# Performance work log

Measured on AMD Instinct MI355X. Metric: run time of the kernel, lower is better.

## Reference

```python
"""One inference step of a hybrid decoder trunk (DEPTH layers, parallel head groups, Hymba style).

Each layer: x + W_out [ gMLP_chunk(h) * silu(z_A) ,  NSA(h) * silu(z_B) ],  h = RMSNorm(x),
with ONE combined input projection whose columns feed both head groups. Final RMSNorm.
  * head group A (D_A = 512 channels, 8 groups of 64): chunked spatial-gating MLP,
    u * (tril(W_s) v + b) inside 128-position chunks aligned to absolute positions.
  * head group B (8 query heads x 64, 2 KV heads per branch): native sparse attention with
    compressed-block, selected-block (top-16 gathered blocks of 64) and sliding-window (512)
    branches, each with its own K/V projection, combined by sigmoid gates.

Inputs:
  x_prompt (BATCH, SEQ, D_MODEL), x_sample (DEC_BATCH, DEC_SEQ, D_MODEL)
  cache_kv (DEPTH, N_PHYS, PAGE_SIZE, 4, N_KV, HEAD_DIM)  paged rows [cmp_k raw, cmp_v raw, slc_k rotated, slc_v]
  state_win (DEPTH, DEC_BATCH, WIN_BUF, 2, N_KV, HEAD_DIM)  last WIN_BUF = min(WINDOW, PAST_LEN) window-branch [k rotated, v]
  page_table (DEC_BATCH, N_PAGES) int32
  weights (see setup_inputs)
Outputs (tuple):
  y_prompt (BATCH, SEQ, D_MODEL)
  y_sample (DEC_BATCH, DEC_SEQ, D_MODEL)
  new_kv_prompt (DEPTH, BATCH, SEQ, 4, N_KV, HEAD_DIM)
  new_win_prompt (DEPTH, BATCH, WIN_BUF, 2, N_KV, HEAD_DIM)
  new_kv_sample (DEPTH, DEC_BATCH, DEC_SEQ, 4, N_KV, HEAD_DIM)
  new_win_sample (DEPTH, DEC_BATCH, WIN_BUF, 2, N_KV, HEAD_DIM)
  new_chunk_v_sample (DEPTH, DEC_BATCH, DEC_SEQ, D_A)  normalised v rows of the open gMLP chunk
"""
import jax, jax.numpy as jnp
from jax import lax
import numpy as np

D_MODEL = 1024
BATCH = 8
SEQ = 2048
DEPTH = 1
DEC_BATCH = 32
DEC_SEQ = 8
PAST_LEN = 16384
PAGE_SIZE = 128

HEAD_DIM = 64
D_MIX = D_MODEL
D_A = D_MIX // 2
A_GROUPS = D_A // HEAD_DIM
CHUNK = 128
N_HEADS = (D_MIX - D_A) // HEAD_DIM
D_B = N_HEADS * HEAD_DIM
N_KV = 2
GQA = N_HEADS // N_KV
KV_COLS = N_KV * HEAD_DIM
CMP_BLOCK = 32
CMP_STRIDE = 16
CMP_RATIO = CMP_BLOCK // CMP_STRIDE
CMP_HIDDEN = 128
SLC_BLOCK = 64
TOP_N = 16
WINDOW = 512
ROPE_THETA = 10000.0
EPS = 1e-6
Q_BLOCK = 64
WIN_QBLOCK = 128
SCALE = HEAD_DIM ** -0.5
NEG = -1e30
FORCE = 1e9
D_IN = 3 * D_A + D_B + 6 * KV_COLS + 3 * N_HEADS + D_B


def rmsnorm(x, g):
    xf = x.astype(jnp.float32)
    y = xf * lax.rsqrt(jnp.mean(xf * xf, axis=-1, keepdims=True) + EPS)
    return y.astype(x.dtype) * g


def layernorm(x, g, b):
    xf = x.astype(jnp.float32)
    mu = jnp.mean(xf, axis=-1, keepdims=True)
    var = jnp.mean(jnp.square(xf - mu), axis=-1, keepdims=True)
    return ((xf - mu) * lax.rsqrt(var + EPS)).astype(x.dtype) * g + b


def rope(x, pos):
    half = HEAD_DIM // 2
    inv = ROPE_THETA ** (-jnp.arange(half, dtype=jnp.float32) / half)
    ang = pos.astype(jnp.float32)[:, None] * inv
    shape = (pos.shape[0],) + (1,) * (x.ndim - 3) + (half,)
    cos = jnp.cos(ang).reshape(shape)
    sin = jnp.sin(ang).reshape(shape)
    xf = x.astype(jnp.float32)
    x1, x2 = xf[..., :half], xf[..., half:]
    return jnp.concatenate([x1 * cos - x2 * sin, x2 * cos + x1 * sin], axis=-1).astype(x.dtype)


def masked_softmax(s, mask):
    s = jnp.where(mask, s.astype(jnp.float32), NEG)
    e = jnp.where(mask, jnp.exp(s - jnp.max(s, axis=-1, keepdims=True)), 0.0)
    return e / jnp.maximum(jnp.sum(e, axis=-1, keepdims=True), 1.0)


def project(x, norm_g, w_in):
    B, T, _ = x.shape
    p = rmsnorm(x, norm_g) @ w_in
    cuts = np.cumsum([D_A, D_A, D_A, D_B, 6 * KV_COLS, 3 * N_HEADS]).tolist()
    u, v, z_a, q, kv, g, z_b = jnp.split(p, cuts, axis=-1)
    return (jax.nn.gelu(u), jax.nn.gelu(v), z_a,
            q.reshape(B, T, N_KV, GQA, HEAD_DIM),
            kv.reshape(B, T, 6, N_KV, HEAD_DIM),
            jax.nn.sigmoid(g.reshape(B, T, N_KV, GQA, 3)), z_b)


def chunk_gmlp(u, v, ln_g, ln_b, w_s, b_s):
    B, T, _ = v.shape
    v = layernorm(v, ln_g, ln_b)
    n_c = -(-T // CHUNK)
    vp = jnp.pad(v, ((0, 0), (0, n_c * CHUNK - T), (0, 0))).reshape(B, n_c, CHUNK, A_GROUPS, HEAD_DIM)
    w = w_s * jnp.tril(jnp.ones((CHUNK, CHUNK), w_s.dtype))
    mixed = jnp.einsum('gts,bcsgd->bctgd', w, vp) + b_s.T[None, None, :, :, None]
    mixed = mixed.reshape(B, n_c * CHUNK, D_A)[:, :T]
    return u * mixed, v


def compress(k_raw, pe, w1, b1, w2, n_cmp):
    B = k_raw.shape[0]
    n_seg = n_cmp + CMP_RATIO - 1
    seg = k_raw[:, :n_seg * CMP_STRIDE].reshape(B, n_seg, CMP_STRIDE, N_KV, HEAD_DIM)
    seg = seg.transpose(0, 1, 3, 2, 4).reshape(B, n_seg, N_KV, CMP_STRIDE * HEAD_DIM)
    w1r = w1.reshape(CMP_RATIO, CMP_STRIDE * HEAD_DIM, CMP_HIDDEN)
    pe_r = pe.reshape(CMP_RATIO, CMP_STRIDE * HEAD_DIM)
    part = jnp.einsum('bnhx,rxk->bnhrk', seg, w1r) + jnp.einsum('rx,rxk->rk', pe_r, w1r)
    acc = b1
    for r in range(CMP_RATIO):
        acc = acc + part[:, r:r + n_cmp, :, r]
    return jax.nn.gelu(acc) @ w2


def cmp_attend(q, kc, vc, tq):
    n_cmp = kc.shape[1]
    s = jnp.einsum('bthgd,bnhd->bhgtn', q, kc) * SCALE
    end = jnp.arange(n_cmp) * CMP_STRIDE + CMP_BLOCK - 1
    p = masked_softmax(s, end[None, :] <= tq[:, None])
    return jnp.einsum('bhgtn,bnhd->bthgd', p.astype(vc.dtype), vc), p


def select_blocks(p, tq, n_cmp, n_slc):
    i = jnp.arange(n_cmp)[:, None]
    j = jnp.arange(n_slc)[None, :]
    start = i * CMP_STRIDE
    overlap = ((start <= j * SLC_BLOCK + SLC_BLOCK - 1) & (start + CMP_BLOCK - 1 >= j * SLC_BLOCK)).astype(jnp.float32)
    imp = jnp.einsum('bhgtn,nj->bhtj', p, overlap)
    tb = (tq // SLC_BLOCK)[:, None]
    valid = j * SLC_BLOCK <= tq[:, None]
    forced = (j == 0) | (j == tb) | (j == tb - 1)
    score = jnp.where(forced, FORCE, jnp.where(valid, imp, NEG))
    _, sel = lax.top_k(score, min(TOP_N, n_slc))
    return sel


def sel_attend(q, kb, vb, kpos, tq):
    B, T = q.shape[:2]
    kb = kb.reshape(B, N_KV, T, -1, HEAD_DIM)
    vb = vb.reshape(B, N_KV, T, -1, HEAD_DIM)
    kpos = kpos.reshape(B, N_KV, T, -1)
    s = jnp.einsum('bthgd,bhtkd->bhgtk', q, kb) * SCALE
    p = masked_softmax(s, (kpos <= tq[None, None, :, None])[:, :, None])
    return jnp.einsum('bhgtk,bhtkd->bthgd', p.astype(vb.dtype), vb)


def win_attend(q, k, v, tq, kpos):
    s = jnp.einsum('bthgd,bkhd->bhgtk', q, k) * SCALE
    dist = tq[:, None] - kpos[None, :]
    mask = (dist >= 0) & (dist < WINDOW) & (kpos[None, :] >= 0)
    p = masked_softmax(s, mask)
    return jnp.einsum('bhgtk,bkhd->bthgd', p.astype(v.dtype), v)


def combine(g, o_cmp, o_slc, o_win):
    B, T = g.shape[:2]
    o = g[..., 0:1] * o_cmp + g[..., 1:2] * o_slc + g[..., 2:3] * o_win
    return o.reshape(B, T, D_B)


def merge(a, z_a, b, z_b, w_out):
    return jnp.concatenate([a * jax.nn.silu(z_a), b * jax.nn.silu(z_b)], axis=-1) @ w_out


def nsa_prompt(q, kv, g, pe, w1, b1, w2, win_buf):
    B, T = q.shape[:2]
    tq = jnp.arange(T)
    kc, vc, ks, vs, kw, vw = (kv[:, :, i] for i in range(6))
    qr, ks, kw = rope(q, tq), rope(ks, tq), rope(kw, tq)
    n_cmp = (T - CMP_BLOCK) // CMP_STRIDE + 1
    kcmp = compress(kc, pe[0], w1[0], b1[0], w2[0], n_cmp)
    vcmp = compress(vc, pe[1], w1[1], b1[1], w2[1], n_cmp)
    o_cmp, p = cmp_attend(q, kcmp, vcmp, tq)
    n_slc = -(-T // SLC_BLOCK)
    sel = select_blocks(p, tq, n_cmp, n_slc)
    ks_blk = ks.reshape(B, n_slc, SLC_BLOCK, N_KV, HEAD_DIM)
    vs_blk = vs.reshape(B, n_slc, SLC_BLOCK, N_KV, HEAD_DIM)
    bi = jnp.arange(B)[:, None, None, None]
    hi = jnp.arange(N_KV)[None, :, None, None]
    nq = T // Q_BLOCK

    def sel_block(args):
        qb, selb, tb = args
        kb = ks_blk[bi, selb, :, hi]
        vb = vs_blk[bi, selb, :, hi]
        kpos = selb[..., None] * SLC_BLOCK + jnp.arange(SLC_BLOCK)
        return sel_attend(qb, kb, vb, kpos, tb)

    o_slc = lax.map(sel_block, (qr.reshape(B, nq, Q_BLOCK, N_KV, GQA, HEAD_DIM).swapaxes(0, 1),
                                sel.reshape(B, N_KV, nq, Q_BLOCK, -1).transpose(2, 0, 1, 3, 4),
                                tq.reshape(nq, Q_BLOCK)))
    o_slc = o_slc.swapaxes(0, 1).reshape(B, T, N_KV, GQA, HEAD_DIM)
    kvw = jnp.stack([kw, vw], axis=2)
    kvw_pad = jnp.pad(kvw, ((0, 0), (WINDOW, 0), (0, 0), (0, 0), (0, 0)))
    nb = T // WIN_QBLOCK

    def win_block(args):
        qb, b0 = args
        kvb = lax.dynamic_slice_in_dim(kvw_pad, b0, WIN_QBLOCK + WINDOW, axis=1)
        tb = b0 + jnp.arange(WIN_QBLOCK)
        kpos = b0 - WINDOW + jnp.arange(WIN_QBLOCK + WINDOW)
        return win_attend(qb, kvb[:, :, 0], kvb[:, :, 1], tb, kpos)

    o_win = lax.map(win_block, (qr.reshape(B, nb, WIN_QBLOCK, N_KV, GQA, HEAD_DIM).swapaxes(0, 1),
                                jnp.arange(nb) * WIN_QBLOCK))
    o_win = o_win.swapaxes(0, 1).reshape(B, T, N_KV, GQA, HEAD_DIM)
    rows = jnp.stack([kc, vc, ks, vs], axis=2)
    win_state = kvw_pad[:, -win_buf:]
    return combine(g, o_cmp, o_slc, o_win), rows, win_state


def nsa_sample(q, kv, g, cache_kv, layer, page_table, win_prev, pe, w1, b1, w2):
    Bd, T = q.shape[:2]
    tq = PAST_LEN + jnp.arange(T)
    L = PAST_LEN + T
    n_pages = PAST_LEN // PAGE_SIZE
    kc, vc, ks, vs, kw, vw = (kv[:, :, i] for i in range(6))
    qr, ks, kw = rope(q, tq), rope(ks, tq), rope(kw, tq)
    past = cache_kv[layer, page_table, :, 0:2].reshape(Bd, PAST_LEN, 2, N_KV, HEAD_DIM)
    full = jnp.concatenate([past, jnp.stack([kc, vc], axis=2)], axis=1)
    n_cmp = (L - CMP_BLOCK) // CMP_STRIDE + 1
    kcmp = compress(full[:, :, 0], pe[0], w1[0], b1[0], w2[0], n_cmp)
    vcmp = compress(full[:, :, 1], pe[1], w1[1], b1[1], w2[1], n_cmp)
    o_cmp, p = cmp_attend(q, kcmp, vcmp, tq)
    n_slc = -(-L // SLC_BLOCK)
    sel = select_blocks(p, tq, n_cmp, n_slc)
    pos = sel[..., None] * SLC_BLOCK + jnp.arange(SLC_BLOCK)
    bi = jnp.arange(Bd)[:, None, None, None, None]
    hi = jnp.arange(N_KV)[None, :, None, None, None]
    phys = page_table[bi, jnp.minimum(pos // PAGE_SIZE, n_pages - 1)]
    off = pos % PAGE_SIZE
    from_past = (pos < PAST_LEN)[..., None]
    new_i = jnp.clip(pos - PAST_LEN, 0, T - 1)
    kb = jnp.where(from_past, cache_kv[layer, phys, off, 2, hi], ks[bi, new_i, hi])
    vb = jnp.where(from_past, cache_kv[layer, phys, off, 3, hi], vs[bi, new_i, hi])
    o_slc = sel_attend(qr, kb, vb, pos, tq)
    win_buf = win_prev.shape[1]
    buf = jnp.concatenate([win_prev, jnp.stack([kw, vw], axis=2)], axis=1)
    kpos = PAST_LEN - win_buf + jnp.arange(win_buf + T)
    o_win = win_attend(qr, buf[:, :, 0], buf[:, :, 1], tq, kpos)
    rows = jnp.stack([kc, vc, ks, vs], axis=2)
    return combine(g, o_cmp, o_slc, o_win), rows, buf[:, -win_buf:]


def setup_inputs(seed: int = 0) -> dict:
    key = jax.random.key(seed)
    ks = jax.random.split(key, 17)
    n_pages = PAST_LEN // PAGE_SIZE
    n_used = DEC_BATCH * n_pages
    n_phys = n_used + max(1, n_used // 4)
    win_buf = min(WINDOW, PAST_LEN)

    def nrm(k, shape, scale):
        return jax.random.normal(k, shape, jnp.float32) * scale

    perm = jax.random.permutation(ks[4], n_phys)
    return {
        'x_prompt': nrm(ks[0], (BATCH, SEQ, D_MODEL), 1.0),
        'x_sample': nrm(ks[1], (DEC_BATCH, DEC_SEQ, D_MODEL), 1.0),
        'cache_kv': nrm(ks[2], (DEPTH, n_phys, PAGE_SIZE, 4, N_KV, HEAD_DIM), 1.0),
        'state_win': nrm(ks[3], (DEPTH, DEC_BATCH, win_buf, 2, N_KV, HEAD_DIM), 1.0),
        'page_table': perm[:n_used].reshape(DEC_BATCH, n_pages).astype(jnp.int32),
        'norm_g': 1.0 + nrm(ks[5], (DEPTH, D_MODEL), 0.02),
        'w_in': nrm(ks[6], (DEPTH, D_MODEL, D_IN), D_MODEL ** -0.5),
        'ln_g': 1.0 + nrm(ks[7], (DEPTH, D_A), 0.02),
        'ln_b': nrm(ks[8], (DEPTH, D_A), 0.02),
        'w_s': nrm(ks[9], (DEPTH, A_GROUPS, CHUNK, CHUNK), CHUNK ** -0.5),
        'b_s': 1.0 + nrm(ks[10], (DEPTH, A_GROUPS, CHUNK), 0.1),
        'cmp_pos': nrm(ks[11], (DEPTH, 2, CMP_BLOCK, HEAD_DIM), 0.1),
        'w_cmp1': nrm(ks[12], (DEPTH, 2, CMP_BLOCK * HEAD_DIM, CMP_HIDDEN), (CMP_BLOCK * HEAD_DIM) ** -0.5),
        'b_cmp1': nrm(ks[13], (DEPTH, 2, CMP_HIDDEN), 0.02),
        'w_cmp2': nrm(ks[14], (DEPTH, 2, CMP_HIDDEN, HEAD_DIM), CMP_HIDDEN ** -0.5),
        'w_out': nrm(ks[15], (DEPTH, D_MIX, D_MODEL), D_MIX ** -0.5),
        'final_g': 1.0 + nrm(ks[16], (D_MODEL,), 0.02),
    }


def reference(x_prompt, x_sample, cache_kv, state_win, page_table, norm_g, w_in, ln_g, ln_b,
              w_s, b_s, cmp_pos, w_cmp1, b_cmp1, w_cmp2, w_out, final_g):
    win_buf = min(WINDOW, PAST_LEN)
    x_p, x_s = x_prompt, x_sample
    kv_p, win_p, kv_s, win_s, v_s = [], [], [], [], []
    for l in range(DEPTH):
        u, v, z_a, q, kv, g, z_b = project(x_p, norm_g[l], w_in[l])
        a_out, _ = chunk_gmlp(u, v, ln_g[l], ln_b[l], w_s[l], b_s[l])
        b_out, rows, win = nsa_prompt(q, kv, g, cmp_pos[l], w_cmp1[l], b_cmp1[l], w_cmp2[l], win_buf)
        x_p = x_p + merge(a_out, z_a, b_out, z_b, w_out[l])
        kv_p.append(rows)
        win_p.append(win)
        u, v, z_a, q, kv, g, z_b = project(x_s, norm_g[l], w_in[l])
        a_out, v_rows = chunk_gmlp(u, v, ln_g[l], ln_b[l], w_s[l], b_s[l])
        b_out, rows, win = nsa_sample(q, kv, g, cache_kv, l, page_table, state_win[l],
                                      cmp_pos[l], w_cmp1[l], b_cmp1[l], w_cmp2[l])
        x_s = x_s + merge(a_out, z_a, b_out, z_b, w_out[l])
        kv_s.append(rows)
        win_s.append(win)
        v_s.append(v_rows)
    y_prompt = rmsnorm(x_p, final_g)
    y_sample = rmsnorm(x_s, final_g)
    return (y_prompt, y_sample, jnp.stack(kv_p), jnp.stack(win_p), jnp.stack(kv_s), jnp.stack(win_s), jnp.stack(v_s))
```

## Files before the change

### kernel.hip

```cpp
#include <hip/hip_runtime.h>
#include <stdint.h>
#include <cstdio>

namespace pg8 {
#define PG8_LAS __attribute__((address_space(3)))
typedef unsigned short bf16_t;
typedef short bf16x8 __attribute__((ext_vector_type(8)));
typedef float f32x4 __attribute__((ext_vector_type(4)));
typedef unsigned u32x4 __attribute__((ext_vector_type(4)));
constexpr int BM = 256, BK = 64, HALF = 128, HTB = HALF * BK * 2  , STAGE_BYTES = 8 * HTB, NXCD = 8, WGM = 8;

__host__ __device__ __forceinline__ int lds_byte(int r, int c) { const int st = (r >> 4) * 2 + (c >> 5), rr = r & 15, cc = c & 31, ob = rr * 64 + cc * 2; return st * 1024 + (ob ^ (((ob >> 9) & 1) << 5)); }
__host__ __device__ __forceinline__ void stage_rc(int b, int& R, int& C) { const int st = b / 1024, sb = b % 1024, swz = sb ^ (((sb >> 9) & 1) << 5); R = (st >> 1) * 16 + swz / 64; C = (st & 1) * 32 + (swz % 64) / 2; }
__host__ __device__ __forceinline__ int perm32(int rho) { const int n = rho >> 4, i = rho & 15; return 8 * (i >> 2) + 4 * n + (i & 3); }

struct Unit { int pm, pn; };
struct Gemm { const bf16_t* A; const bf16_t* Bt; int M, N, K; };

struct StaticOrder {
    int nM, nN, nwg, G, c;
    __host__ __device__ void init(int M, int N, int G_, int c_) { nM = M / BM; nN = N / BM; nwg = nM * nN; G = G_; c = c_; }
    __host__ __device__ bool next(int i, Unit& u) const {
        const long L = (long)i * G + c; if (L >= nwg) return false;
        int wgid = (int)L; { const int q = nwg / NXCD, r = nwg % NXCD, xcd = wgid % NXCD, off = wgid / NXCD; wgid = (xcd < r ? xcd * (q + 1) : r * (q + 1) + (xcd - r) * q) + off; }
        const int nig = WGM * nN, gid = wgid / nig, fm = gid * WGM, gsz = (nM - fm) < WGM ? (nM - fm) : WGM;
        u.pm = fm + ((wgid % nig) % gsz); u.pn = (wgid % nig) / gsz; return true;
    }
    __device__ __forceinline__ void a_ready(const Unit&) const {}
    __device__ __forceinline__ void done(const Unit&) const {}
};

__device__ __forceinline__ unsigned cvt_pk_bf16(float lo, float hi) { unsigned r; asm volatile("v_cvt_pk_bf16_f32 %0, %1, %2" : "=v"(r) : "v"(lo), "v"(hi)); return r; }
template <class Epi, class Sched, bool ALIGN_EPI = false, bool SP2 = false>
__device__ __forceinline__ void gemm_phase(PG8_LAS unsigned char* lds, const Gemm g, const Sched& S, const Epi& E) {
    const int tid = threadIdx.x, wid = __builtin_amdgcn_readfirstlane(tid >> 6), lane = tid & 63, wr = wid >> 2, wc = wid & 3, fr = lane & 15, fq = lane >> 4;
    const int K = g.K, nt = K / BK;
    unsigned voffA[2], voffB[2];
#pragma unroll
    for (int i = 0; i < 2; ++i) { int R, C; stage_rc(tid * 16 + i * 8192, R, C); const int Rb = Epi::PERM ? ((R & ~31) + perm32(R & 31)) : R;
        voffA[i] = (unsigned)(R * K + C) * 2u; voffB[i] = (unsigned)(Rb * K + C) * 2u; }
    const size_t kstep = (size_t)(BK * 2);
    const size_t hstep = (size_t)HALF * K * 2;
    const size_t tstep = 2 * hstep;
    const unsigned ldsw = (unsigned)wid * 1024u;
    const int aoff = lds_byte(wr * 64 + fr, fq * 8), boff = lds_byte(wc * 32 + fr, fq * 8);
#define PG8_SA(b, h) (((b) * 2 + (h)) * HTB)
#define PG8_SB(b, h) ((4 + (b) * 2 + (h)) * HTB)
#define PG8_STAGE(bufoff, gbase, voff) do { _Pragma("unroll") for (int _i = 0; _i < 2; ++_i) \
        __builtin_amdgcn_global_load_lds((const unsigned*)((const char*)(gbase) + (voff)[_i]), (PG8_LAS unsigned*)(lds + (bufoff) + ldsw + _i * 8192), 16, 0, 0); } while (0)
#define PG8_LDA(dst, b, h) do { _Pragma("unroll") for (int m = 0; m < 4; ++m) _Pragma("unroll") for (int k = 0; k < 2; ++k) dst[m][k] = *(const PG8_LAS bf16x8*)(lds + PG8_SA(b, h) + aoff + m * 2048 + k * 1024); } while (0)
#define PG8_LDB(dst, b, h) do { _Pragma("unroll") for (int n = 0; n < 2; ++n) _Pragma("unroll") for (int k = 0; k < 2; ++k) dst[n][k] = *(const PG8_LAS bf16x8*)(lds + PG8_SB(b, h) + boff + n * 2048 + k * 1024); } while (0)
#define PG8_MMA(ai, bj, At, Bt) do { __builtin_amdgcn_s_setprio(1); _Pragma("unroll") for (int m = 0; m < 4; ++m) _Pragma("unroll") for (int n = 0; n < 2; ++n) _Pragma("unroll") for (int k = 0; k < 2; ++k) \
        acc[ai][bj][m][n] = __builtin_amdgcn_mfma_f32_16x16x32_bf16(Bt[n][k], At[m][k], acc[ai][bj][m][n], 0, 0, 0); __builtin_amdgcn_s_setprio(0); } while (0)
#define PG8_WAIT_V(n) asm volatile("s_waitcnt vmcnt(" #n ")" ::: "memory")
#define PG8_WAIT_L(n) asm volatile("s_waitcnt lgkmcnt(" #n ")" ::: "memory")
#define PG8_BAR __builtin_amdgcn_s_barrier()
#define PG8_SCHED __builtin_amdgcn_sched_barrier(0)
    Unit cur, nxt; int ui = 0;
    if (!S.next(0, cur)) return;
    f32x4 acc[2][2][4][2];
#pragma unroll
    for (int a = 0; a < 2; ++a)
#pragma unroll
        for (int b = 0; b < 2; ++b)
#pragma unroll
            for (int m = 0; m < 4; ++m)
#pragma unroll
                for (int n = 0; n < 2; ++n) acc[a][b][m][n] = (f32x4){0.f, 0.f, 0.f, 0.f};
    bf16x8 At[4][2], B0[2][2], B1[2][2];
    const char* cA = (const char*)g.A + (size_t)cur.pm * tstep; const char* cB = (const char*)g.Bt + (size_t)cur.pn * tstep;
    S.a_ready(cur);
    if constexpr (SP2) {
        PG8_STAGE(PG8_SB(0, 0), cB, voffB); PG8_STAGE(PG8_SB(0, 1), cB + hstep, voffB); PG8_STAGE(PG8_SA(0, 0), cA, voffA); PG8_STAGE(PG8_SA(0, 1), cA + hstep, voffA);
        if (wr == 1) PG8_BAR;
        PG8_WAIT_V(2); PG8_BAR;
        PG8_STAGE(PG8_SB(1, 0), cB + kstep, voffB); PG8_STAGE(PG8_SA(1, 0), cA + kstep, voffA); PG8_STAGE(PG8_SB(1, 1), cB + hstep + kstep, voffB);
        PG8_WAIT_V(6); PG8_BAR;
    } else {
        PG8_STAGE(PG8_SB(0, 0), cB, voffB); PG8_STAGE(PG8_SA(0, 0), cA, voffA); PG8_STAGE(PG8_SB(0, 1), cB + hstep, voffB); PG8_STAGE(PG8_SA(0, 1), cA + hstep, voffA);
        if (wr == 1) PG8_BAR;
        PG8_WAIT_V(4); PG8_BAR;
        PG8_STAGE(PG8_SB(1, 0), cB + kstep, voffB); PG8_STAGE(PG8_SA(1, 0), cA + kstep, voffA); PG8_STAGE(PG8_SB(1, 1), cB + hstep + kstep, voffB);
        PG8_WAIT_V(6); PG8_BAR;
    }
    for (;;) {
        const bool has_next = S.next(ui + 1, nxt);
        const char* nA = has_next ? (const char*)g.A + (size_t)nxt.pm * tstep : cA; const char* nB = has_next ? (const char*)g.Bt + (size_t)nxt.pn * tstep : cB;
        for (int t = 0; t < nt; t += 2) {
            const bool last = (t == nt - 2);
            const char* a1 = cA + (size_t)(t + 1) * kstep;
            const char* a2 = last ? nA : cA + (size_t)(t + 2) * kstep; const char* b2 = last ? nB : cB + (size_t)(t + 2) * kstep;
            const char* a3 = a2 + kstep; const char* b3 = b2 + kstep;
            if (last && has_next) S.a_ready(nxt);
            if constexpr (SP2) {
            PG8_LDB(B0, 0, 0); PG8_LDB(B1, 0, 1); PG8_SCHED; PG8_LDA(At, 0, 0); PG8_STAGE(PG8_SA(1, 1), a1 + hstep, voffA);
            PG8_WAIT_V(8); PG8_WAIT_L(0); PG8_BAR; PG8_MMA(0, 0, At, B0); PG8_MMA(0, 1, At, B1); PG8_BAR; PG8_SCHED;
            PG8_LDA(At, 0, 1); PG8_STAGE(PG8_SB(0, 0), b2, voffB); PG8_STAGE(PG8_SB(0, 1), b2 + hstep, voffB); PG8_STAGE(PG8_SA(0, 0), a2, voffA);
            PG8_WAIT_V(8); PG8_WAIT_L(0); PG8_BAR; PG8_MMA(1, 0, At, B0); PG8_MMA(1, 1, At, B1); PG8_BAR; PG8_SCHED;
            PG8_LDB(B0, 1, 0); PG8_LDB(B1, 1, 1); PG8_SCHED; PG8_LDA(At, 1, 0); PG8_STAGE(PG8_SA(0, 1), a2 + hstep, voffA);
            PG8_WAIT_V(8); PG8_WAIT_L(0); PG8_BAR; PG8_MMA(0, 0, At, B0); PG8_MMA(0, 1, At, B1); PG8_BAR; PG8_SCHED;
            PG8_LDA(At, 1, 1); PG8_STAGE(PG8_SB(1, 0), b3, voffB); PG8_STAGE(PG8_SB(1, 1), b3 + hstep, voffB); PG8_STAGE(PG8_SA(1, 0), a3, voffA);
            PG8_WAIT_V(8); PG8_WAIT_L(0); PG8_BAR; PG8_MMA(1, 0, At, B0); PG8_MMA(1, 1, At, B1); PG8_BAR; PG8_SCHED;
            } else {
            PG8_LDB(B0, 0, 0); PG8_SCHED; PG8_LDA(At, 0, 0); PG8_STAGE(PG8_SA(1, 1), a1 + hstep, voffA);
            PG8_WAIT_L(8); PG8_BAR; PG8_WAIT_L(0); PG8_MMA(0, 0, At, B0); PG8_BAR; PG8_SCHED;
            PG8_LDB(B1, 0, 1); PG8_STAGE(PG8_SB(0, 0), b2, voffB);
            PG8_BAR; PG8_WAIT_L(0); PG8_MMA(0, 1, At, B1); PG8_BAR;
            PG8_LDA(At, 0, 1); PG8_STAGE(PG8_SA(0, 0), a2, voffA);
            PG8_BAR; PG8_WAIT_L(0); PG8_MMA(1, 0, At, B0); PG8_BAR; PG8_SCHED;
            PG8_STAGE(PG8_SB(0, 1), b2 + hstep, voffB);
            PG8_WAIT_V(6); PG8_BAR; PG8_MMA(1, 1, At, B1); PG8_BAR;
            PG8_LDB(B0, 1, 0); PG8_SCHED; PG8_LDA(At, 1, 0); PG8_STAGE(PG8_SA(0, 1), a2 + hstep, voffA);
            PG8_WAIT_L(8); PG8_BAR; PG8_WAIT_L(0); PG8_MMA(0, 0, At, B0); PG8_BAR; PG8_SCHED;
            PG8_LDB(B1, 1, 1); PG8_STAGE(PG8_SB(1, 0), b3, voffB);
            PG8_BAR; PG8_WAIT_L(0); PG8_MMA(0, 1, At, B1); PG8_BAR;
            PG8_LDA(At, 1, 1); PG8_STAGE(PG8_SA(1, 0), a3, voffA);
            PG8_BAR; PG8_WAIT_L(0); PG8_MMA(1, 0, At, B0); PG8_BAR; PG8_SCHED;
            PG8_STAGE(PG8_SB(1, 1), b3 + hstep, voffB);
            PG8_WAIT_V(6); PG8_BAR; PG8_MMA(1, 1, At, B1); PG8_BAR;
            }
        }
        if constexpr (ALIGN_EPI) { if (wr == 0) PG8_BAR; }
        if constexpr (!Epi::AFTER_DRAIN) { E(acc, cur, wr, wc, fr, fq); S.done(cur); }
        if (!has_next) break;
#pragma unroll
        for (int a = 0; a < 2; ++a)
#pragma unroll
            for (int b = 0; b < 2; ++b)
#pragma unroll
                for (int m = 0; m < 4; ++m)
#pragma unroll
                    for (int n = 0; n < 2; ++n) acc[a][b][m][n] = (f32x4){0.f, 0.f, 0.f, 0.f};
        cur = nxt; cA = nA; cB = nB; ++ui;
        if constexpr (ALIGN_EPI) { if (wr == 1) PG8_BAR; }
    }
    PG8_WAIT_V(0);
    if constexpr (!ALIGN_EPI) { if (wr == 0) PG8_BAR; }
    PG8_BAR;
    if constexpr (Epi::AFTER_DRAIN) { E.fused(acc, cur, wr, wc, fr, fq, lds, wid, lane); S.done(cur); }
#undef PG8_SA
#undef PG8_SB
#undef PG8_STAGE
#undef PG8_LDA
#undef PG8_LDB
#undef PG8_MMA
#undef PG8_WAIT_V
#undef PG8_WAIT_L
#undef PG8_BAR
#undef PG8_SCHED
}
}

#define XB_TMO      128
#define XB_XCNT(j)  (256  + 64 * (j))
#define XB_XSUB(j)  (1280 + 64 * (j))
#define XB_XGEN(j)  (2304 + 64 * (j))
#define XB_TOP      3328
#define XB_TOPGEN   3392
#define XCD_BAR_WORDS 3456
#define XB_SPIN_CAP (1u << 18)
#define LAS __attribute__((address_space(3)))

__device__ __forceinline__ unsigned xb_ld(unsigned* p)              { return __hip_atomic_load(p, __ATOMIC_RELAXED, __HIP_MEMORY_SCOPE_AGENT); }
__device__ __forceinline__ unsigned xb_add(unsigned* p, unsigned v) { return __hip_atomic_fetch_add(p, v, __ATOMIC_RELAXED, __HIP_MEMORY_SCOPE_AGENT); }
__device__ __forceinline__ unsigned xb_xcc_id() { return (unsigned)__builtin_amdgcn_s_getreg((3 << 11) | 20) & 0xFu; }
#define XB_SPIN(cond, bar) do { unsigned _sp = 0; while (cond) { __builtin_amdgcn_s_sleep(1); \
    if ((++_sp & 255u) == 0u) { if (xb_ld(&(bar)[XB_TMO])) break; if (_sp > XB_SPIN_CAP) { atomicAdd(&(bar)[XB_TMO], 1u); break; } } } } while (0)

struct XcdBarrier {
    unsigned* bar; unsigned x;
    volatile LAS unsigned* st;
};

__device__ __forceinline__ XcdBarrier xcd_barrier_post(unsigned* bar, volatile LAS unsigned* st) {
    XcdBarrier b; b.bar = bar; b.x = xb_xcc_id(); b.st = st;
    if (threadIdx.x == 0) (void)xb_add(&bar[XB_XCNT(b.x)], 1u);
    return b;
}
__device__ __forceinline__ void xcd_barrier_complete(unsigned* bar, unsigned x, unsigned& nloc, unsigned& nx) {
    const unsigned G = gridDim.x * gridDim.y * gridDim.z;
    unsigned sum, cnt, mine, sp = 0u;
    for (;;) {
        sum = 0u; cnt = 0u; mine = 0u;
#pragma unroll
        for (unsigned j = 0; j < 16; ++j) { const unsigned c = xb_ld(&bar[XB_XCNT(j)]); sum += c; cnt += (c > 0u) ? 1u : 0u; mine = (j == x) ? c : mine; }
        if (sum == G) break;
        __builtin_amdgcn_s_sleep(1);
        if ((++sp & 255u) == 0u) { if (xb_ld(&bar[XB_TMO])) break; if (sp > XB_SPIN_CAP) { atomicAdd(&bar[XB_TMO], 1u); break; } }
    }
    nloc = mine > 0u ? mine : 1u; nx = cnt > 0u ? cnt : 1u;
}

__device__ __forceinline__ void xcd_barrier(const XcdBarrier& b) {
    asm volatile("s_waitcnt vmcnt(0)" ::: "memory");
    __syncthreads();
    if (threadIdx.x == 0) {
        unsigned* bar = b.bar;
        __builtin_amdgcn_s_waitcnt(0);
        unsigned nloc = b.st[0], nx = b.st[1];
        if (nloc == 0u) { xcd_barrier_complete(bar, b.x, nloc, nx); b.st[0] = nloc; b.st[1] = nx; }
        const unsigned old = xb_add(&bar[XB_XSUB(b.x)], 1u);
        const unsigned gen = old / nloc;
        if (old + 1u == (gen + 1u) * nloc) {
            __builtin_amdgcn_fence(__ATOMIC_RELEASE, "agent");
            asm volatile("s_waitcnt vmcnt(0)" ::: "memory");
            const unsigned og = xb_add(&bar[XB_TOP], 1u);
            const unsigned tg = og / nx;
            if (og + 1u == (tg + 1u) * nx) xb_add(&bar[XB_TOPGEN], 1u);
            else XB_SPIN(xb_ld(&bar[XB_TOPGEN]) == tg, bar);
            __builtin_amdgcn_fence(__ATOMIC_ACQUIRE, "agent");
            xb_add(&bar[XB_XGEN(b.x)], 1u);
            asm volatile("s_waitcnt vmcnt(0)" ::: "memory");
        } else {
            XB_SPIN(xb_ld(&bar[XB_XGEN(b.x)]) == gen, bar);
            __builtin_amdgcn_fence(__ATOMIC_ACQUIRE, "agent");
            asm volatile("s_waitcnt vmcnt(0)" ::: "memory");
        }
    }
    __syncthreads();
}


typedef float f32x4 __attribute__((ext_vector_type(4)));
typedef unsigned u32x4 __attribute__((ext_vector_type(4)));
typedef unsigned u32x2 __attribute__((ext_vector_type(2)));
typedef short bf16x8 __attribute__((ext_vector_type(8)));
typedef unsigned short bf16_t;
namespace {
constexpr int D_MODEL = 1024, BATCH = 8, SEQ = 2048, DEC_B = 32, DEC_T = 8, PAST = 16384, PAGE = 128, NPAGES = 128;
constexpr int NPROMPT = BATCH * SEQ, NSAMP = DEC_B * DEC_T, NTOK = NPROMPT + NSAMP;
constexpr int D_IN = 3352, NV = 3584;
constexpr int C_U = 0, C_V = 512, C_ZA = 1024, C_Q = 1536, C_KC = 2048, C_VC = 2176, C_KS = 2304, C_VS = 2432, C_KW = 2560, C_VW = 2688, C_G = 2816, C_ZB = 2840;
constexpr float EPS = 1e-6f, SCALE = 0.125f, NEGF = -1e30f, FORCEF = 1e9f;
constexpr size_t O_YP = 0, O_YS = 16777216, O_KVP = 17039360, O_WINP = 25427968, O_KVS = 26476544, O_WINS = 26607616, O_VS = 30801920;
constexpr int LDS_BYTES = 147456, MISC_OFF = 131072;
constexpr int NTHREADS = 512, NWAVES = 8;

struct Params {
    const float *x_prompt, *x_sample, *cache, *state_win; const int* page_table;
    const float *norm_g, *w_in, *ln_g, *ln_b, *w_s, *b_s, *cmp_pos, *w_cmp1, *b_cmp1, *w_cmp2, *w_out, *final_g;
    float* out;
    unsigned* ctl;
    bf16_t *XN, *WinT, *WoutT, *W1T, *W2T, *WSB, *U, *GV, *SZA, *Q, *QR, *KC, *VC, *KS, *VS, *KW, *VW, *SZB, *MRG;
    bf16_t *CKP, *CVTP, *CKS, *CVTS, *VSTT, *VWTT;
    float *VST, *SG, *ROPE, *CBP;
    float *P, *QR1, *mrg, *ypre, *hidp, *hids, *ckp, *cks;
    int lo, hi, li, pad;
};

__device__ __forceinline__ float bf2f(bf16_t v) { return __uint_as_float((unsigned)v << 16); }
__device__ __forceinline__ unsigned pk2(float lo, float hi) { return pg8::cvt_pk_bf16(lo, hi); }
__device__ __forceinline__ float fast_exp(float x) { return __builtin_amdgcn_exp2f(x * 1.4426950408889634f); }
__device__ __forceinline__ float fast_sigmoid(float x) { return __builtin_amdgcn_rcpf(1.0f + fast_exp(-x)); }
__device__ __forceinline__ float gelu_fast(float x) { const float u = 1.5957691216057308f * (x + 0.044715f * x * x * x); return x * fast_sigmoid(u); }
__device__ __forceinline__ float silu_fast(float x) { return x * fast_sigmoid(x); }
__device__ __forceinline__ float wave_sum(float v) {
#pragma unroll
    for (int o = 1; o < 64; o <<= 1) v += __shfl_xor(v, o);
    return v; }
__device__ __forceinline__ float wave_max(float v) {
#pragma unroll
    for (int o = 1; o < 64; o <<= 1) v = fmaxf(v, __shfl_xor(v, o));
    return v; }
__device__ __forceinline__ const float* xrow(const Params& p, int r) { return r < NPROMPT ? p.x_prompt + (size_t)r * D_MODEL : p.x_sample + (size_t)(r - NPROMPT) * D_MODEL; }

__device__ __forceinline__ int vgroup_actual(int vg) {
    const int tile = vg >> 3, gi = vg & 7, bj = gi >> 2, wc = gi & 3;
    if (tile < 2) return C_U + tile * 256 + gi * 32;
    if (tile < 4) return C_V + (tile - 2) * 256 + gi * 32;
    if (tile < 6) return C_ZA + (tile - 4) * 256 + gi * 32;
    if (tile < 8) return C_Q + (tile - 6) * 256 + wc * 64 + bj * 32;
    if (tile == 8) return C_KC + gi * 32;
    if (tile == 9) return (wc < 2 ? C_KS + wc * 64 : C_KW + (wc - 2) * 64) + bj * 32;
    if (tile == 10) return gi < 4 ? C_VS + gi * 32 : C_VW + (gi - 4) * 32;
    if (tile < 13) return C_ZB + (tile - 11) * 256 + gi * 32;
    return gi == 0 ? C_G : -1;
}

__device__ __forceinline__ void tr_item(const float* src, int ld_src, bf16_t* dst, int ld_dst, LAS float* scr, int lane) {
    if (src) {
#pragma unroll 8
        for (int i = 0; i < 32; ++i) { const int kk = 2 * i + (lane >> 5); scr[kk * 33 + (lane & 31)] = src[(size_t)kk * ld_src + (lane & 31)]; }
    }
    asm volatile("s_waitcnt lgkmcnt(0)" ::: "memory");
    const int c = lane & 7;
#pragma unroll
    for (int j = 0; j < 4; ++j) { const int n = (lane >> 3) + 8 * j; const LAS float* s = scr + (8 * c) * 33 + n;
        u32x4 o = (u32x4){0u, 0u, 0u, 0u};
        if (src) { o.x = pk2(s[0 * 33], s[1 * 33]); o.y = pk2(s[2 * 33], s[3 * 33]); o.z = pk2(s[4 * 33], s[5 * 33]); o.w = pk2(s[6 * 33], s[7 * 33]); }
        *(u32x4*)(dst + (size_t)n * ld_dst + 8 * c) = o; }
    asm volatile("s_waitcnt lgkmcnt(0)" ::: "memory");
}
__device__ __forceinline__ void rms_row_to_bf16(const float* xr_, const float* g, bf16_t* orow, int lane) {
    const f32x4* xr = (const f32x4*)xr_ + lane; const f32x4* gr = (const f32x4*)g + lane;
    f32x4 v[4]; float s = 0.f;
#pragma unroll
    for (int j = 0; j < 4; ++j) { v[j] = xr[64 * j]; s += (v[j].x * v[j].x + v[j].y * v[j].y) + (v[j].z * v[j].z + v[j].w * v[j].w); }
    const float rs = 1.0f / sqrtf(wave_sum(s) * (1.0f / D_MODEL) + EPS);
    unsigned long long* o8 = (unsigned long long*)orow + lane;
#pragma unroll
    for (int j = 0; j < 4; ++j) { const f32x4 gg = gr[64 * j];
        o8[64 * j] = (unsigned long long)pk2(v[j].x * rs * gg.x, v[j].y * rs * gg.y) | ((unsigned long long)pk2(v[j].z * rs * gg.z, v[j].w * rs * gg.w) << 32); }
}
__device__ __forceinline__ void p0_prologue(const Params& p, LAS unsigned char* lds) {
    const int tid = threadIdx.x, lane = tid & 63, wave = __builtin_amdgcn_readfirstlane(tid >> 6);
    const int G = gridDim.x, gw = blockIdx.x * NWAVES + wave, NGW = G * NWAVES, gt = blockIdx.x * NTHREADS + tid, NGT = G * NTHREADS;
    LAS float* scr = (LAS float*)(lds + wave * 16384);
    constexpr int I_IN = 16 * 112, I_OUT = 16 * 32, I_W1 = 2 * 32 * 4, I_W2 = 2 * 2 * 2, I_ALL = I_IN + I_OUT + I_W1 + I_W2;
    for (int it = gw; it < I_ALL; it += NGW) {
        int r = it;
        if (r < I_IN) { const int kb = r / 112, vg = r % 112, ac = vgroup_actual(vg);
            tr_item(ac >= 0 ? p.w_in + (size_t)(64 * kb) * D_IN + ac : nullptr, D_IN, p.WinT + (size_t)(32 * vg) * D_MODEL + 64 * kb, D_MODEL, scr, lane); continue; }
        r -= I_IN;
        if (r < I_OUT) { const int kb = r / 32, ng = r % 32; tr_item(p.w_out + (size_t)(64 * kb) * D_MODEL + 32 * ng, D_MODEL, p.WoutT + (size_t)(32 * ng) * D_MODEL + 64 * kb, D_MODEL, scr, lane); continue; }
        r -= I_OUT;
        if (r < I_W1) { const int kv = r / 128, kb = (r % 128) / 4, ng = r % 4;
            tr_item(p.w_cmp1 + ((size_t)kv * 2048 + 64 * kb) * 128 + 32 * ng, 128, p.W1T + ((size_t)kv * 128 + 32 * ng) * 2048 + 64 * kb, 2048, scr, lane); continue; }
        r -= I_W1;
        { const int kv = r / 4, kb = (r % 4) / 2, ng = r % 2;
            tr_item(p.w_cmp2 + ((size_t)kv * 128 + 64 * kb) * 64 + 32 * ng, 64, p.W2T + ((size_t)kv * 64 + 32 * ng) * 128 + 64 * kb, 128, scr, lane); }
    }
    for (int m = gw; m < NTOK; m += NGW) rms_row_to_bf16(xrow(p, m), p.norm_g, p.XN + (size_t)m * D_MODEL, lane);
    for (int idx = gt; idx < 2056 * 32; idx += NGT) {
        const int pi = idx >> 5, i = idx & 31; const double pos = pi < 2048 ? (double)pi : (double)(PAST + pi - 2048);
        double inv = 1.0; for (int k = 0; k < i; ++k) inv *= 0.7498942093324559;
        const double a = pos * inv, k = rint(a * 0.15915494309189535), r = fma(-k, 2.4492935982947064e-16, fma(-k, 6.283185307179586, a)), r2 = r * r;
        double sn = 1.0, cs = 1.0;
#pragma unroll
        for (int n = 13; n >= 1; --n) { sn = 1.0 - sn * r2 / (double)((2 * n) * (2 * n + 1)); cs = 1.0 - cs * r2 / (double)((2 * n - 1) * (2 * n)); }
        p.ROPE[2 * idx] = (float)cs; p.ROPE[2 * idx + 1] = (float)(sn * r);
    }
    for (int idx = gt; idx < DEC_B * 504 * 64; idx += NGT) { const int b = idx / (504 * 64), o4 = idx % (504 * 64);
        ((f32x4*)(p.out + O_WINS + (size_t)b * 512 * 256))[o4] = ((const f32x4*)(p.state_win + (size_t)b * 512 * 256 + 8 * 256))[o4]; }
    for (int idx = gt; idx < 8 * 128 * 128; idx += NGT) { const int t = (idx >> 7) & 127, s = idx & 127; p.WSB[idx] = s <= t ? (bf16_t)(pk2(p.w_s[idx], 0.f) & 0xffffu) : (bf16_t)0; }
    if (blockIdx.x < 32) {
        const int kv = blockIdx.x >> 4, part = blockIdx.x & 15, hid = tid & 127, sub = tid >> 7;
        float s = 0.f; const int x0 = part * 128 + sub * 32;
        for (int x = x0; x < x0 + 32; ++x) s += p.cmp_pos[kv * 2048 + x] * p.w_cmp1[((size_t)kv * 2048 + x) * 128 + hid];
        __syncthreads();
        LAS float* rd = (LAS float*)lds; rd[tid] = s; __syncthreads();
        if (tid < 128) p.CBP[(kv * 16 + part) * 128 + tid] = (rd[tid] + rd[128 + tid]) + (rd[256 + tid] + rd[384 + tid]);
        __syncthreads();
    }
}

struct EpiInProj {
    static constexpr bool PERM = true, AFTER_DRAIN = false;
    const Params& p;
    __device__ __forceinline__ static void st8(bf16_t* dst, const float (&v)[8]) { u32x4 w; w.x = pk2(v[0], v[1]); w.y = pk2(v[2], v[3]); w.z = pk2(v[4], v[5]); w.w = pk2(v[6], v[7]); *(u32x4*)dst = w; }
    __device__ __forceinline__ static void st8f(float* dst, const float (&v)[8]) { *(f32x4*)dst = (f32x4){v[0], v[1], v[2], v[3]}; *(f32x4*)(dst + 4) = (f32x4){v[4], v[5], v[6], v[7]}; }
    __device__ __forceinline__ static void get8(const f32x4 (&a)[2], float (&v)[8]) { v[0] = a[0][0]; v[1] = a[0][1]; v[2] = a[0][2]; v[3] = a[0][3]; v[4] = a[1][0]; v[5] = a[1][1]; v[6] = a[1][2]; v[7] = a[1][3]; }
    __device__ __forceinline__ void operator()(const f32x4 (&acc)[2][2][4][2], const pg8::Unit& u, int wr, int wc, int fr, int fq) const {
        const int tile = u.pn, c8 = 8 * fq;
#pragma unroll
        for (int ai = 0; ai < 2; ++ai)
#pragma unroll
            for (int m = 0; m < 4; ++m) {
                const int row = u.pm * 256 + ai * 128 + wr * 64 + m * 16 + fr;
                const bool samp = row >= NPROMPT; const int sr = row - NPROMPT;
                const int b = samp ? sr >> 3 : row >> 11, t = samp ? sr & 7 : row & 2047, pi = samp ? 2048 + t : t;
                float* outrow = samp ? p.out + O_KVS + (size_t)sr * 512 : p.out + O_KVP + (size_t)row * 512;
                float* winrow = samp ? p.out + O_WINS + ((size_t)b * 512 + 504 + t) * 256 : (t >= SEQ - 512 ? p.out + O_WINP + ((size_t)b * 512 + t - (SEQ - 512)) * 256 : nullptr);
                float v0[8], v1[8]; get8(acc[ai][0][m], v0); get8(acc[ai][1][m], v1);
                if (tile < 6 || tile == 11 || tile == 12) {
                    bf16_t* dst; int cb; bool is_gelu = tile < 4;
                    if (tile < 2) { dst = p.U; cb = tile * 256; } else if (tile < 4) { dst = p.GV; cb = (tile - 2) * 256; } else if (tile < 6) { dst = p.SZA; cb = (tile - 4) * 256; } else { dst = p.SZB; cb = (tile - 11) * 256; }
#pragma unroll
                    for (int e = 0; e < 8; ++e) { v0[e] = is_gelu ? gelu_fast(v0[e]) : silu_fast(v0[e]); v1[e] = is_gelu ? gelu_fast(v1[e]) : silu_fast(v1[e]); }
                    bf16_t* d = dst + (size_t)row * 512 + cb + 32 * wc + c8;
                    u32x4 w0, w1; w0.x = pk2(v0[0], v0[1]); w0.y = pk2(v0[2], v0[3]); w0.z = pk2(v0[4], v0[5]); w0.w = pk2(v0[6], v0[7]);
                    w1.x = pk2(v1[0], v1[1]); w1.y = pk2(v1[2], v1[3]); w1.z = pk2(v1[4], v1[5]); w1.w = pk2(v1[6], v1[7]);
                    *(u32x4*)d = w0; *(u32x4*)(d + 128) = w1;
                    if (tile == 2 || tile == 3) {
                        float s = 0.f, q = 0.f;
#pragma unroll
                        for (int k = 0; k < 4; ++k) { const unsigned a = w0[k], c = w1[k];
                            const float a0 = __uint_as_float(a << 16), a1 = __uint_as_float(a & 0xffff0000u), c0 = __uint_as_float(c << 16), c1 = __uint_as_float(c & 0xffff0000u);
                            s += (a0 + a1) + (c0 + c1); q += (a0 * a0 + a1 * a1) + (c0 * c0 + c1 * c1); }
                        s += __shfl_xor(s, 16); s += __shfl_xor(s, 32); q += __shfl_xor(q, 16); q += __shfl_xor(q, 32);
                        if (fq == 0) { float* st = p.VST + ((size_t)row * 8 + (tile - 2) * 4 + wc) * 2; st[0] = s; st[1] = q; }
                    }
                } else if (tile == 6 || tile == 7 || tile == 9) {
                    const float* rp = p.ROPE + ((size_t)pi * 32 + c8) * 2; float cs[16];
#pragma unroll
                    for (int k = 0; k < 4; ++k) { const f32x4 t4 = *(const f32x4*)(rp + 4 * k); cs[4 * k] = t4[0]; cs[4 * k + 1] = t4[1]; cs[4 * k + 2] = t4[2]; cs[4 * k + 3] = t4[3]; }
                    float r0[8], r1[8];
#pragma unroll
                    for (int e = 0; e < 8; ++e) { const float c = cs[2 * e], s = cs[2 * e + 1]; r0[e] = v0[e] * c - v1[e] * s; r1[e] = v1[e] * c + v0[e] * s; }
                    if (tile != 9) {
                        const int hh = (tile - 6) * 4 + wc; const size_t o = (size_t)row * 512 + hh * 64 + c8;
#pragma unroll
                        for (int e = 0; e < 8; ++e) { v0[e] *= SCALE; v1[e] *= SCALE; r0[e] *= SCALE; r1[e] *= SCALE; }
                        st8(p.Q + o, v0); st8(p.Q + o + 32, v1); st8(p.QR + o, r0); st8(p.QR + o + 32, r1);
                    } else if (wc < 2) {
                        const int h = wc; st8f(outrow + 256 + h * 64 + c8, r0); st8f(outrow + 256 + h * 64 + 32 + c8, r1);
                        st8(p.KS + (size_t)row * 128 + h * 64 + c8, r0); st8(p.KS + (size_t)row * 128 + h * 64 + 32 + c8, r1);
                    } else {
                        const int h = wc - 2; st8(p.KW + (size_t)row * 128 + h * 64 + c8, r0); st8(p.KW + (size_t)row * 128 + h * 64 + 32 + c8, r1);
                        if (winrow) { st8f(winrow + h * 64 + c8, r0); st8f(winrow + h * 64 + 32 + c8, r1); }
                    }
                } else if (tile == 8) {
                    st8f(outrow + 32 * wc + c8, v0); st8f(outrow + 128 + 32 * wc + c8, v1);
                    st8(p.KC + (size_t)row * 128 + 32 * wc + c8, v0); st8(p.VC + (size_t)row * 128 + 32 * wc + c8, v1);
                } else if (tile == 10) {
                    st8f(outrow + 384 + 32 * wc + c8, v0); st8(p.VS + (size_t)row * 128 + 32 * wc + c8, v0);
                    st8(p.VW + (size_t)row * 128 + 32 * wc + c8, v1); if (winrow) st8f(winrow + 128 + 32 * wc + c8, v1);
                    if (!samp) { const size_t to = ((size_t)(b * 2 + (wc >> 1)) * 64 + 32 * (wc & 1) + c8) * SEQ + t;
#pragma unroll
                        for (int e = 0; e < 8; ++e) { p.VSTT[to + (size_t)e * SEQ] = (bf16_t)(pk2(v0[e], 0.f) & 0xffffu); p.VWTT[to + (size_t)e * SEQ] = (bf16_t)(pk2(v1[e], 0.f) & 0xffffu); } }
                } else {
                    if (wc == 0 && fq < 3) {
#pragma unroll
                        for (int e = 0; e < 8; ++e) v0[e] = fast_sigmoid(v0[e]);
                        st8f(p.SG + (size_t)row * 24 + c8, v0);
                    }
                }
            }
    }
};

__device__ __forceinline__ void gmlp_unit(const Params& p, LAS unsigned char* lds, int unit) {
    int tid_ = threadIdx.x; asm volatile("" : "+v"(tid_));
    const int tid = tid_, lane = tid & 63, wave = tid >> 6, c = lane & 15, q = lane >> 4;
    const int ch = unit >> 3, g = unit & 7, r0 = ch * 128;
    LAS float* stat = (LAS float*)(lds + 32768); LAS bf16_t* VT = (LAS bf16_t*)lds;
    __syncthreads();
    if (tid < 128) { const float* st = p.VST + (size_t)(r0 + tid) * 16; float s = 0.f, qq = 0.f;
#pragma unroll
        for (int k = 0; k < 8; ++k) { s += st[2 * k]; qq += st[2 * k + 1]; }
        const float mu = s * (1.0f / 512.0f), var = fmaxf(qq * (1.0f / 512.0f) - mu * mu, 0.f); stat[2 * tid] = mu; stat[2 * tid + 1] = 1.0f / sqrtf(var + EPS); }
    __syncthreads();
    { const int tok = tid >> 2, cs = (tid & 3) * 16; const bf16_t* src = p.GV + (size_t)(r0 + tok) * 512 + g * 64 + cs;
      const u32x4 a = *(const u32x4*)src, b = *(const u32x4*)(src + 8); const float mu = stat[2 * tok], rs = stat[2 * tok + 1];
      const float* lg = p.ln_g + g * 64 + cs; const float* lb = p.ln_b + g * 64 + cs;
#pragma unroll
      for (int e = 0; e < 16; ++e) { const unsigned w = e < 8 ? a[e >> 1] : b[(e - 8) >> 1]; const float v = (e & 1) ? __uint_as_float(w & 0xffff0000u) : __uint_as_float(w << 16);
          const float vn = (v - mu) * rs * lg[e] + lb[e]; VT[(cs + e) * 136 + tok] = (bf16_t)(pk2(vn, 0.f) & 0xffffu); } }
    __syncthreads();
    f32x4 acc[4];
#pragma unroll
    for (int i = 0; i < 4; ++i) acc[i] = (f32x4){0.f, 0.f, 0.f, 0.f};
    const int nks = (wave >> 1) + 1; const bf16_t* wrow = p.WSB + ((size_t)g * 128 + wave * 16 + c) * 128 + 8 * q;
    for (int ks = 0; ks < nks; ++ks) {
        const bf16x8 wf = *(const bf16x8*)(wrow + 32 * ks);
#pragma unroll
        for (int dt = 0; dt < 4; ++dt) { const bf16x8 vf = *(const LAS bf16x8*)(VT + (dt * 16 + c) * 136 + 32 * ks + 8 * q);
            acc[dt] = __builtin_amdgcn_mfma_f32_16x16x32_bf16(vf, wf, acc[dt], 0, 0, 0); }
    }
    const int t = wave * 16 + c; const float bs = p.b_s[g * 128 + t]; const size_t ro = (size_t)(r0 + t) * 512 + g * 64, mo = (size_t)(r0 + t) * 1024 + g * 64;
#pragma unroll
    for (int dt = 0; dt < 4; ++dt) { const int d = dt * 16 + 4 * q; const u32x2 uu = *(const u32x2*)(p.U + ro + d), zz = *(const u32x2*)(p.SZA + ro + d);
        const float o0 = (acc[dt][0] + bs) * __uint_as_float(uu.x << 16) * __uint_as_float(zz.x << 16), o1 = (acc[dt][1] + bs) * __uint_as_float(uu.x & 0xffff0000u) * __uint_as_float(zz.x & 0xffff0000u);
        const float o2 = (acc[dt][2] + bs) * __uint_as_float(uu.y << 16) * __uint_as_float(zz.y << 16), o3 = (acc[dt][3] + bs) * __uint_as_float(uu.y & 0xffff0000u) * __uint_as_float(zz.y & 0xffff0000u);
        u32x2 w; w.x = pk2(o0, o1); w.y = pk2(o2, o3); *(u32x2*)(p.MRG + mo + d) = w; }
}
__device__ __forceinline__ void gmlp_sample_unit(const Params& p, int b) {
    int tid_ = threadIdx.x; asm volatile("" : "+v"(tid_));
    const int c = tid_, g = c >> 6; float vn[8];
#pragma unroll
    for (int t = 0; t < 8; ++t) { const int r = NPROMPT + b * 8 + t; const float* st = p.VST + (size_t)r * 16; float s = 0.f, qq = 0.f;
#pragma unroll
        for (int k = 0; k < 8; ++k) { s += st[2 * k]; qq += st[2 * k + 1]; }
        const float mu = s * (1.0f / 512.0f), var = fmaxf(qq * (1.0f / 512.0f) - mu * mu, 0.f), rs = 1.0f / sqrtf(var + EPS);
        vn[t] = (bf2f(p.GV[(size_t)r * 512 + c]) - mu) * rs * p.ln_g[c] + p.ln_b[c]; p.out[O_VS + (size_t)(b * 8 + t) * 512 + c] = vn[t]; }
#pragma unroll
    for (int t = 0; t < 8; ++t) { const int r = NPROMPT + b * 8 + t; const float* w = p.w_s + ((size_t)g * 128 + t) * 128; float m = p.b_s[g * 128 + t];
#pragma unroll
        for (int s = 0; s < 8; ++s) if (s <= t) m += w[s] * vn[s];
        p.MRG[(size_t)r * 1024 + c] = (bf16_t)(pk2(bf2f(p.U[(size_t)r * 512 + c]) * m * bf2f(p.SZA[(size_t)r * 512 + c]), 0.f) & 0xffffu); }
}
template <bool SAMPLE> __device__ __forceinline__ void compress_unit(const Params& p, LAS unsigned char* lds, int unit) {
    constexpr int BROW = 144;
    int tid_ = threadIdx.x; asm volatile("" : "+v"(tid_));
    const int tid = tid_, lane = tid & 63, wave = __builtin_amdgcn_readfirstlane(tid >> 6), c = lane & 15, q = lane >> 4;
    int b, kv, h, quarter = 0;
    if (SAMPLE) { quarter = unit & 3; h = (unit >> 2) & 1; kv = (unit >> 3) & 1; b = unit >> 4; } else { kv = unit & 1; b = unit >> 1; h = wave >> 2; }
    const int sq0 = SAMPLE ? 256 * quarter + 32 * wave : 32 * (wave & 3);
    LAS unsigned char* Bb = lds; LAS float* XB = (LAS float*)(lds + 73728); LAS float* FX = XB + 8 * 128; LAS float* RED = FX + 128; LAS float* CB = RED + 512;
    __syncthreads();
    if (tid < 128) { float s = p.b_cmp1[kv * 128 + tid];
#pragma unroll
        for (int k = 0; k < 16; ++k) s += p.CBP[(kv * 16 + k) * 128 + tid];
        CB[tid] = s; }
    const float* fbase[2]; const bf16_t* hbase[2];
#pragma unroll
    for (int st = 0; st < 2; ++st) { const int tok0 = 16 * (sq0 + 16 * st + c);
        if (SAMPLE) { const int phys = p.page_table[b * NPAGES + (tok0 >> 7)]; fbase[st] = p.cache + ((((size_t)phys * PAGE + (tok0 & 127)) * 4 + kv) * 2 + h) * 64 + 8 * q; hbase[st] = nullptr; }
        else { hbase[st] = (kv ? p.VC : p.KC) + (size_t)(b * SEQ + tok0) * 128 + h * 64 + 8 * q; fbase[st] = nullptr; } }
#define LOADA(ks_, f_) do { const int toff_ = (ks_) >> 1, dh_ = ((ks_) & 1) * 32; _Pragma("unroll") for (int st = 0; st < 2; ++st) { \
        if (SAMPLE) { const f32x4 a_ = *(const f32x4*)(fbase[st] + toff_ * 512 + dh_), b_ = *(const f32x4*)(fbase[st] + toff_ * 512 + dh_ + 4); \
            u32x4 w_; w_.x = pk2(a_.x, a_.y); w_.y = pk2(a_.z, a_.w); w_.z = pk2(b_.x, b_.y); w_.w = pk2(b_.z, b_.w); f_[st] = __builtin_bit_cast(bf16x8, w_); } \
        else f_[st] = *(const bf16x8*)(hbase[st] + toff_ * 128 + dh_); } } while (0)
    const int n0 = tid >> 3, wpart = tid & 7; const bf16_t* wsrc0 = p.W1T + ((size_t)kv * 128 + n0) * 2048 + wpart * 8; const int wdst0 = n0 * BROW + wpart * 16;
#define WSRC(j) (wsrc0 + ((j) & 1) * (64 * 2048) + ((j) >> 1) * 1024)
#define WDST(j) (wdst0 + (j) * (64 * BROW))
    u32x4 wreg[4];
#pragma unroll
    for (int j = 0; j < 4; ++j) wreg[j] = *(const u32x4*)(WSRC(j));
#pragma unroll
    for (int j = 0; j < 4; ++j) *(LAS u32x4*)(Bb + WDST(j)) = wreg[j];
    f32x4 acc[2][16];
#pragma unroll
    for (int st = 0; st < 2; ++st)
#pragma unroll
        for (int nt = 0; nt < 16; ++nt) acc[st][nt] = (f32x4){0.f, 0.f, 0.f, 0.f};
    bf16x8 af[2], an[2]; LOADA(0, af);
    __syncthreads();
    for (int s = 0; s < 16; ++s) {
        if (s < 15) {
#pragma unroll
            for (int j = 0; j < 4; ++j) wreg[j] = *(const u32x4*)(WSRC(j) + 64 * (s + 1)); }
        LAS unsigned char* buf = Bb + (s & 1) * (256 * BROW);
#pragma unroll
        for (int kk = 0; kk < 2; ++kk) { const int ks = 2 * s + kk;
            if (ks < 31) LOADA(ks + 1, an);
#pragma unroll
            for (int ng = 0; ng < 4; ++ng) {
                bf16x8 wf[4];
#pragma unroll
                for (int k = 0; k < 4; ++k) wf[k] = *(const LAS bf16x8*)(buf + (16 * (4 * ng + k) + c) * BROW + (kk * 32 + 8 * q) * 2);
#pragma unroll
                for (int k = 0; k < 4; ++k) { acc[0][4 * ng + k] = __builtin_amdgcn_mfma_f32_16x16x32_bf16(wf[k], af[0], acc[0][4 * ng + k], 0, 0, 0);
                    acc[1][4 * ng + k] = __builtin_amdgcn_mfma_f32_16x16x32_bf16(wf[k], af[1], acc[1][4 * ng + k], 0, 0, 0); }
                asm volatile("" ::: "memory");
            }
            af[0] = an[0]; af[1] = an[1]; }
        if (s < 15) { LAS unsigned char* nb = Bb + ((s + 1) & 1) * (256 * BROW);
#pragma unroll
            for (int j = 0; j < 4; ++j) *(LAS u32x4*)(nb + WDST(j)) = wreg[j]; }
        __syncthreads();
    }
#undef LOADA
#undef WSRC
#undef WDST
    if (c == 0) {
#pragma unroll
        for (int nt = 0; nt < 8; ++nt)
#pragma unroll
            for (int r = 0; r < 4; ++r) XB[wave * 128 + 16 * nt + 4 * q + r] = acc[0][8 + nt][r]; }
    if (SAMPLE && quarter < 3) {
        const int hid = tid & 127, part = tid >> 7, tok0 = 16 * (256 * (quarter + 1)); const int phys = p.page_table[b * NPAGES + (tok0 >> 7)];
        const float* sb = p.cache + ((((size_t)phys * PAGE + (tok0 & 127)) * 4 + kv) * 2 + h) * 64; const float* w1 = p.w_cmp1 + ((size_t)kv * 2048 + 1024) * 128 + hid; float s = 0.f;
        for (int x = part * 256; x < part * 256 + 256; ++x) s += sb[(x >> 6) * 512 + (x & 63)] * w1[(size_t)x * 128];
        RED[tid] = s; }
    __syncthreads();
    if (SAMPLE && quarter < 3 && tid < 128) FX[tid] = (RED[tid] + RED[128 + tid]) + (RED[256 + tid] + RED[384 + tid]);
    __syncthreads();
    const LAS float* nxt = (wave < 7) ? XB + (wave + 1) * 128 : FX;
    f32x4 o2[2][4];
#pragma unroll
    for (int st = 0; st < 2; ++st)
#pragma unroll
        for (int dt = 0; dt < 4; ++dt) o2[st][dt] = (f32x4){0.f, 0.f, 0.f, 0.f};
#pragma unroll
    for (int k2 = 0; k2 < 4; ++k2) {
        bf16x8 hf[2];
#pragma unroll
        for (int st = 0; st < 2; ++st) { float hv[8];
#pragma unroll
            for (int j = 0; j < 8; ++j) { const int nt = 2 * k2 + (j >> 2), r = j & 3, hid = 16 * nt + 4 * q + r;
                float sh = __shfl(acc[st][8 + nt][r], (lane + 1) & 63); const float bnd0 = __shfl(acc[1][8 + nt][r], (lane - 15) & 63);
                if (c == 15) sh = (st == 0) ? bnd0 : nxt[hid];
                hv[j] = gelu_fast(acc[st][nt][r] + sh + CB[hid]); }
            u32x4 w; w.x = pk2(hv[0], hv[1]); w.y = pk2(hv[2], hv[3]); w.z = pk2(hv[4], hv[5]); w.w = pk2(hv[6], hv[7]); hf[st] = __builtin_bit_cast(bf16x8, w); }
#pragma unroll
        for (int dt = 0; dt < 4; ++dt) { const bf16_t* w2 = p.W2T + ((size_t)kv * 64 + 16 * dt + c) * 128 + 32 * k2 + 4 * q;
            const u32x2 lo = *(const u32x2*)w2, hi = *(const u32x2*)(w2 + 16); u32x4 w; w.x = lo.x; w.y = lo.y; w.z = hi.x; w.w = hi.y; const bf16x8 wf = __builtin_bit_cast(bf16x8, w);
            o2[0][dt] = __builtin_amdgcn_mfma_f32_16x16x32_bf16(wf, hf[0], o2[0][dt], 0, 0, 0);
            o2[1][dt] = __builtin_amdgcn_mfma_f32_16x16x32_bf16(wf, hf[1], o2[1][dt], 0, 0, 0); }
    }
    constexpr int NK = SAMPLE ? 1024 : 128, NC = SAMPLE ? 1023 : 127; const int seq = b * 2 + h;
#pragma unroll
    for (int st = 0; st < 2; ++st) { const int i = sq0 + 16 * st + c; if (i < NC) {
#pragma unroll
        for (int dt = 0; dt < 4; ++dt) { const int d = 16 * dt + 4 * q;
            if (kv == 0) { u32x2 w; w.x = pk2(o2[st][dt][0], o2[st][dt][1]); w.y = pk2(o2[st][dt][2], o2[st][dt][3]); *(u32x2*)((SAMPLE ? p.CKS : p.CKP) + ((size_t)seq * NK + i) * 64 + d) = w; }
            else { bf16_t* vt = (SAMPLE ? p.CVTS : p.CVTP) + ((size_t)seq * 64 + d) * NK + i;
#pragma unroll
                for (int r = 0; r < 4; ++r) vt[(size_t)r * NK] = (bf16_t)(pk2(o2[st][dt][r], 0.f) & 0xffffu); } } } }
}
__device__ __forceinline__ void p2_phase(const Params& p, LAS unsigned char* lds) {
    for (int u = blockIdx.x; u < 1584; u += gridDim.x) {
        if (u < 512) compress_unit<true>(p, lds, u);
        else if (u < 528) compress_unit<false>(p, lds, u - 512);
        else if (u < 1552) gmlp_unit(p, lds, u - 528);
        else gmlp_sample_unit(p, u - 1552);
    }
}

typedef float f32x16 __attribute__((ext_vector_type(16)));
constexpr float LOG2E = 1.4426950408889634f;
constexpr int AT_KB = 0, AT_VB = 18432, AT_IMPW = 36864, AT_SC = 69632, AT_SELM = 77824, AT_UNION = 78080;
__device__ __forceinline__ int s_rowidx(int reg, int hf) { return (reg & 3) + 8 * (reg >> 2) + 4 * hf; }
struct KVSrc { const bf16_t* k; const bf16_t* v; int kstride, vstride; };
__device__ __forceinline__ void kv_load(const KVSrc& s, int key0, int tid, u32x4& kr, u32x4& vr) {
    const int r = tid >> 3, part = tid & 7;
    kr = *(const u32x4*)(s.k + (size_t)(key0 + r) * s.kstride + part * 8);
    vr = *(const u32x4*)(s.v + (size_t)r * s.vstride + key0 + part * 8);
}
__device__ __forceinline__ void kv_store(LAS unsigned char* lds, int buf, int tid, const u32x4& kr, const u32x4& vr) {
    const int r = tid >> 3, part = tid & 7;
    *(LAS u32x4*)(lds + AT_KB + buf * 9216 + r * 144 + part * 16) = kr;
    LAS u32x2* vd = (LAS u32x2*)(lds + AT_VB + buf * 8704 + r * 136 + part * 16); vd[0] = (u32x2){vr.x, vr.y}; vd[1] = (u32x2){vr.z, vr.w};
}
__device__ __forceinline__ void qk_block(LAS unsigned char* lds, int buf, const bf16x8 (&qf)[4], int lane, f32x16 (&S)[2]) {
    const int kr = lane & 31, hf = lane >> 5;
#pragma unroll
    for (int kt = 0; kt < 2; ++kt) {
        f32x16 a = {0.f, 0.f, 0.f, 0.f, 0.f, 0.f, 0.f, 0.f, 0.f, 0.f, 0.f, 0.f, 0.f, 0.f, 0.f, 0.f};
#pragma unroll
        for (int ks = 0; ks < 4; ++ks) { const bf16x8 kf = *(const LAS bf16x8*)(lds + AT_KB + buf * 9216 + (32 * kt + kr) * 144 + (16 * ks + 8 * hf) * 2);
            a = __builtin_amdgcn_mfma_f32_32x32x16_bf16(kf, qf[ks], a, 0, 0, 0); }
        S[kt] = a;
    }
}
__device__ __forceinline__ void pv_block(LAS unsigned char* lds, int buf, const f32x16 (&P)[2], int lane, f32x16 (&O)[2]) {
    const int dr = lane & 31, hf = lane >> 5;
#pragma unroll
    for (int s = 0; s < 4; ++s) {
        const f32x16& pp = P[s >> 1]; const int r0 = 8 * (s & 1);
        u32x4 pw; pw.x = pk2(pp[r0], pp[r0 + 1]); pw.y = pk2(pp[r0 + 2], pp[r0 + 3]); pw.z = pk2(pp[r0 + 4], pp[r0 + 5]); pw.w = pk2(pp[r0 + 6], pp[r0 + 7]);
        const bf16x8 pf = __builtin_bit_cast(bf16x8, pw);
#pragma unroll
        for (int dt = 0; dt < 2; ++dt) { const LAS unsigned char* vb = lds + AT_VB + buf * 8704 + (32 * dt + dr) * 136 + (16 * s + 4 * hf) * 2;
            const u32x2 lo = *(const LAS u32x2*)vb, hi = *(const LAS u32x2*)(vb + 16); u32x4 vw; vw.x = lo.x; vw.y = lo.y; vw.z = hi.x; vw.w = hi.y;
            O[dt] = __builtin_amdgcn_mfma_f32_32x32x16_bf16(__builtin_bit_cast(bf16x8, vw), pf, O[dt], 0, 0, 0); }
    }
}
template <class V> __device__ __forceinline__ void softmax_block(f32x16 (&S)[2], float& m, float& l, f32x16 (&O)[2], const V& valid) {
    float mx = NEGF;
#pragma unroll
    for (int kt = 0; kt < 2; ++kt)
#pragma unroll
        for (int r = 0; r < 16; ++r) { const float s = valid(kt, r) ? S[kt][r] : NEGF; S[kt][r] = s; mx = fmaxf(mx, s); }
    mx = fmaxf(mx, __shfl_xor(mx, 32));
    const float mn = fmaxf(m, mx), alpha = __builtin_amdgcn_exp2f((m - mn) * LOG2E), mb = mn * LOG2E; float ps = 0.f;
#pragma unroll
    for (int kt = 0; kt < 2; ++kt)
#pragma unroll
        for (int r = 0; r < 16; ++r) { const float pr = valid(kt, r) ? __builtin_amdgcn_exp2f(S[kt][r] * LOG2E - mb) : 0.f; S[kt][r] = pr; ps += pr; }
    ps += __shfl_xor(ps, 32);
    l = l * alpha + ps; m = mn;
#pragma unroll
    for (int dt = 0; dt < 2; ++dt) O[dt] = O[dt] * alpha;
}
__device__ __forceinline__ void attn_prompt_unit(const Params& p, LAS unsigned char* lds, int b, int h, int qt) {
    int tid_ = threadIdx.x; asm volatile("" : "+v"(tid_));
    const int tid = tid_, lane = tid & 63, wave = tid >> 6, g = wave >> 1, qh = wave & 1, hf = lane >> 5;
    const int ql = 32 * qh + (lane & 31), tq = qt * 64 + ql, row = b * SEQ + tq, hh = h * 4 + g, seq = b * 2 + h;
    LAS float* IMPW = (LAS float*)(lds + AT_IMPW); LAS float* SC = (LAS float*)(lds + AT_SC); LAS unsigned* SELM = (LAS unsigned*)(lds + AT_SELM); LAS unsigned* UNI = (LAS unsigned*)(lds + AT_UNION);
    __syncthreads();
    if (tid < 64) SELM[tid] = 0u; if (tid == 64) UNI[0] = 0u;
    bf16x8 qf[4];
#pragma unroll
    for (int ks = 0; ks < 4; ++ks) qf[ks] = *(const bf16x8*)(p.Q + (size_t)row * 512 + hh * 64 + 16 * ks + 8 * hf);
    { const KVSrc cs{p.CKP + (size_t)seq * 128 * 64, p.CVTP + (size_t)seq * 64 * 128, 64, 128}; u32x4 k0, v0, k1, v1; kv_load(cs, 0, tid, k0, v0); kv_load(cs, 64, tid, k1, v1);
      kv_store(lds, 0, tid, k0, v0); kv_store(lds, 1, tid, k1, v1); }
    __syncthreads();
    f32x16 out[2];
    {
        f32x16 S0[2], S1[2]; qk_block(lds, 0, qf, lane, S0); qk_block(lds, 1, qf, lane, S1);
        float mx = NEGF;
#pragma unroll
        for (int kt = 0; kt < 2; ++kt)
#pragma unroll
            for (int r = 0; r < 16; ++r) { const int i0 = 32 * kt + s_rowidx(r, hf), i1 = 64 + i0;
                const float a = (16 * i0 + 31 <= tq) ? S0[kt][r] : NEGF, c = (16 * i1 + 31 <= tq) ? S1[kt][r] : NEGF; S0[kt][r] = a; S1[kt][r] = c; mx = fmaxf(mx, fmaxf(a, c)); }
        mx = fmaxf(mx, __shfl_xor(mx, 32)); const float mb = mx * LOG2E; float ps = 0.f;
#pragma unroll
        for (int kt = 0; kt < 2; ++kt)
#pragma unroll
            for (int r = 0; r < 16; ++r) { const int i0 = 32 * kt + s_rowidx(r, hf), i1 = 64 + i0;
                const float a = (16 * i0 + 31 <= tq) ? __builtin_amdgcn_exp2f(S0[kt][r] * LOG2E - mb) : 0.f, c = (16 * i1 + 31 <= tq) ? __builtin_amdgcn_exp2f(S1[kt][r] * LOG2E - mb) : 0.f;
                S0[kt][r] = a; S1[kt][r] = c; ps += a + c; }
        ps += __shfl_xor(ps, 32); const float inv = 1.0f / fmaxf(ps, 1.0f);
#pragma unroll
        for (int kt = 0; kt < 2; ++kt) { S0[kt] = S0[kt] * inv; S1[kt] = S1[kt] * inv; }
        float prevx = 0.f;
#pragma unroll
        for (int tile = 0; tile < 4; ++tile) { const f32x16& T = (tile < 2) ? S0[tile & 1] : S1[tile & 1];
#pragma unroll
            for (int rq = 0; rq < 4; ++rq) { const float gs = (T[4 * rq] + T[4 * rq + 1]) + (T[4 * rq + 2] + T[4 * rq + 3]); const float x = __shfl_xor(T[4 * rq + 3], 32);
                const int J = 8 * tile + 2 * rq + hf; IMPW[(g * 64 + ql) * 32 + J] = gs + (hf ? x : prevx); prevx = x; } }
        out[0] = (f32x16){0.f, 0.f, 0.f, 0.f, 0.f, 0.f, 0.f, 0.f, 0.f, 0.f, 0.f, 0.f, 0.f, 0.f, 0.f, 0.f}; out[1] = out[0];
        pv_block(lds, 0, S0, lane, out); pv_block(lds, 1, S1, lane, out);
        const float g0 = p.SG[(size_t)row * 24 + hh * 3];
        out[0] = out[0] * g0; out[1] = out[1] * g0;
    }
    __syncthreads();
    {
        const int q = tid >> 3, sub = tid & 7;
        if (qt < 16) { if (sub == 0) SELM[q] = 0xffffffffu; if (tid == 0) UNI[0] = 0xffffffffu; }
        else {
#pragma unroll
            for (int e = 0; e < 4; ++e) { const int j = sub * 4 + e; const float im = (IMPW[(0 * 64 + q) * 32 + j] + IMPW[(1 * 64 + q) * 32 + j]) + (IMPW[(2 * 64 + q) * 32 + j] + IMPW[(3 * 64 + q) * 32 + j]);
                SC[q * 32 + j] = (j == 0 || j == qt || j == qt - 1) ? FORCEF : (j <= qt ? im : NEGF); }
        }
    }
    __syncthreads();
    if (qt >= 16) {
        const int q = tid >> 3, sub = tid & 7; unsigned bits = 0u;
#pragma unroll
        for (int e = 0; e < 4; ++e) { const int j = sub * 4 + e; const float sj = SC[q * 32 + j]; int rank = 0;
            for (int k = 0; k < 32; ++k) { const float sk = SC[q * 32 + k]; rank += (sk > sj || (sk == sj && k < j)) ? 1 : 0; }
            if (rank < 16) bits |= 1u << j; }
        atomicOr((unsigned*)(SELM + q), bits); atomicOr((unsigned*)UNI, bits);
    }
    __syncthreads();
    const unsigned selm = SELM[ql]; const unsigned uni = (unsigned)__builtin_amdgcn_readfirstlane((int)UNI[0]);
#pragma unroll
    for (int ks = 0; ks < 4; ++ks) qf[ks] = *(const bf16x8*)(p.QR + (size_t)row * 512 + hh * 64 + 16 * ks + 8 * hf);
    const float g1 = p.SG[(size_t)row * 24 + hh * 3 + 1], g2 = p.SG[(size_t)row * 24 + hh * 3 + 2];
#pragma unroll 1
    for (int br = 0; br < 2; ++br) {
        const KVSrc src = br == 0 ? KVSrc{p.KS + (size_t)b * SEQ * 128 + h * 64, p.VSTT + (size_t)seq * 64 * SEQ, 128, SEQ} : KVSrc{p.KW + (size_t)b * SEQ * 128 + h * 64, p.VWTT + (size_t)seq * 64 * SEQ, 128, SEQ};
        const int jlo = qt >= 8 ? qt - 8 : 0;
        unsigned blk = br == 0 ? (uni & (qt == 31 ? 0xffffffffu : ((2u << qt) - 1u))) : ((qt == 31 ? 0xffffffffu : ((2u << qt) - 1u)) & ~((1u << jlo) - 1u));
        f32x16 O[2]; O[0] = (f32x16){0.f, 0.f, 0.f, 0.f, 0.f, 0.f, 0.f, 0.f, 0.f, 0.f, 0.f, 0.f, 0.f, 0.f, 0.f, 0.f}; O[1] = O[0]; float m = NEGF, l = 0.f;
        int cur = 0; u32x4 kr, vr;
        { const int j0 = __builtin_ctz(blk); kv_load(src, 64 * j0, tid, kr, vr); kv_store(lds, 0, tid, kr, vr); }
        __syncthreads();
        while (blk) {
            const int j = __builtin_ctz(blk); blk &= blk - 1u;
            if (blk) kv_load(src, 64 * __builtin_ctz(blk), tid, kr, vr);
            f32x16 S[2]; qk_block(lds, cur, qf, lane, S);
            if (br == 0) {
                const bool lsel = (selm >> j) & 1u;
                if (j == qt) softmax_block(S, m, l, O, [&](int kt, int r) { return lsel && (32 * kt + s_rowidx(r, hf) <= ql); });
                else softmax_block(S, m, l, O, [&](int, int) { return lsel; });
            } else {
                if (j == qt) softmax_block(S, m, l, O, [&](int kt, int r) { return 32 * kt + s_rowidx(r, hf) <= ql; });
                else if (j == qt - 8) softmax_block(S, m, l, O, [&](int kt, int r) { return 32 * kt + s_rowidx(r, hf) > ql; });
                else softmax_block(S, m, l, O, [&](int, int) { return true; });
            }
            pv_block(lds, cur, S, lane, O);
            if (blk) kv_store(lds, cur ^ 1, tid, kr, vr);
            __syncthreads(); cur ^= 1;
        }
        const float sc = (br == 0 ? g1 : g2) / fmaxf(l, 1.0f);
        out[0] = out[0] + O[0] * sc; out[1] = out[1] + O[1] * sc;
    }
    const size_t ob = (size_t)row * 512 + hh * 64, mb2 = (size_t)row * 1024 + 512 + hh * 64;
#pragma unroll
    for (int dt = 0; dt < 2; ++dt)
#pragma unroll
        for (int rq = 0; rq < 4; ++rq) { const int d = 32 * dt + 8 * rq + 4 * hf; const u32x2 z = *(const u32x2*)(p.SZB + ob + d);
            u32x2 w; w.x = pk2(out[dt][4 * rq] * __uint_as_float(z.x << 16), out[dt][4 * rq + 1] * __uint_as_float(z.x & 0xffff0000u));
            w.y = pk2(out[dt][4 * rq + 2] * __uint_as_float(z.y << 16), out[dt][4 * rq + 3] * __uint_as_float(z.y & 0xffff0000u)); *(u32x2*)(p.MRG + mb2 + d) = w; }
}
__device__ __forceinline__ void p3_prompt(const Params& p, LAS unsigned char* lds) {
    for (int c = blockIdx.x; c < 256; c += gridDim.x) {
        const int vcu = (c & 7) * 32 + (c >> 3), bh = vcu >> 4, x = vcu & 15;
        attn_prompt_unit(p, lds, bh >> 1, bh & 1, 31 - x);
        attn_prompt_unit(p, lds, bh >> 1, bh & 1, x);
    }
}

struct SoftS { float m, l, o; };
__device__ __forceinline__ void tile_step_s(SoftS& st, const LAS float* Kt, const LAS float* Vt, const LAS float* q, LAS float* ps, bool valid, int lane) {
    float s = 0.f;
#pragma unroll 16
    for (int d = 0; d < 64; ++d) s += q[d] * Kt[lane * 65 + d];
    s = valid ? s : NEGF;
    const float mn = fmaxf(st.m, wave_max(s)), sc = __expf(st.m - mn), pr = valid ? __expf(s - mn) : 0.f;
    st.l = st.l * sc + wave_sum(pr); st.m = mn; ps[lane] = pr;
    __syncthreads();
    float o = st.o * sc;
#pragma unroll 16
    for (int k = 0; k < 64; ++k) o += ps[k] * Vt[k * 64 + lane];
    st.o = o;
    __syncthreads();
}
__device__ __forceinline__ void attn_sample_pair(const Params& p, LAS unsigned char* lds, int pairi) {
    int tid_ = threadIdx.x; asm volatile("" : "+v"(tid_));
    const int half = tid_ >> 8, tid = tid_ & 255, lane = tid & 63, g = tid >> 6, bid = pairi * 2 + half;
    const int t = bid & 7, h = (bid >> 3) & 1, b = bid >> 4, r = NPROMPT + b * DEC_T + t, tq = PAST + t, seq = b * 2 + h, hh = h * 4 + g;
    LAS unsigned char* L = lds + half * 57344;
    LAS float* sc = (LAS float*)L; LAS float* Kt = sc + 4 * 1024; LAS float* Vt = Kt + 64 * 65; LAS float* qs = Vt + 64 * 64; LAS float* qrs = qs + 256; LAS float* ps = qrs + 256; LAS float* score = ps + 256; LAS int* sel = (LAS int*)(score + 264);
    __syncthreads();
    qs[g * 64 + lane] = bf2f(p.Q[(size_t)r * 512 + hh * 64 + lane]); qrs[g * 64 + lane] = bf2f(p.QR[(size_t)r * 512 + hh * 64 + lane]);
    __syncthreads();
    const bf16_t* CK = p.CKS + (size_t)seq * 1024 * 64; const bf16_t* CVT = p.CVTS + (size_t)seq * 64 * 1024;
    float mx = NEGF;
    for (int i = lane; i < 1023; i += 64) { float s = 0.f; const u32x4* k4 = (const u32x4*)(CK + (size_t)i * 64);
#pragma unroll
        for (int c = 0; c < 8; ++c) { const u32x4 w = k4[c];
#pragma unroll
            for (int e = 0; e < 4; ++e) s += qs[g * 64 + c * 8 + 2 * e] * __uint_as_float(w[e] << 16) + qs[g * 64 + c * 8 + 2 * e + 1] * __uint_as_float(w[e] & 0xffff0000u); }
        s = (16 * i + 31 <= tq) ? s : NEGF; sc[g * 1024 + i] = s; mx = fmaxf(mx, s); }
    mx = wave_max(mx); float sum = 0.f;
    for (int i = lane; i < 1023; i += 64) { const float e = (16 * i + 31 <= tq) ? __expf(sc[g * 1024 + i] - mx) : 0.f; sc[g * 1024 + i] = e; sum += e; }
    sum = wave_sum(sum); const float inv = 1.0f / fmaxf(sum, 1.0f);
    for (int i = lane; i < 1024; i += 64) sc[g * 1024 + i] = i < 1023 ? sc[g * 1024 + i] * inv : 0.f;
    __syncthreads();
    float ocmp = 0.f;
    for (int i = 0; i < 1024; i += 8) { const u32x4 w = *(const u32x4*)(CVT + (size_t)lane * 1024 + i); const LAS float* pp = sc + g * 1024 + i;
#pragma unroll
        for (int e = 0; e < 4; ++e) ocmp += pp[2 * e] * __uint_as_float(w[e] << 16) + pp[2 * e + 1] * __uint_as_float(w[e] & 0xffff0000u); }
    const int tb = tq >> 6;
    for (int j = tid; j < 257; j += 256) { float im = 0.f; const int lo = max(0, 4 * j - 1), hi = min(1022, 4 * j + 3);
        for (int i = lo; i <= hi; ++i) im += (sc[i] + sc[1024 + i]) + (sc[2048 + i] + sc[3072 + i]);
        const bool forced = (j == 0) || (j == tb) || (j == tb - 1), valid = j * 64 <= tq; score[j] = forced ? FORCEF : (valid ? im : NEGF); }
    __syncthreads();
    for (int j = tid; j < 257; j += 256) { const float sj = score[j]; int rank = 0; for (int k = 0; k < 257; ++k) { const float sk = score[k]; rank += (sk > sj || (sk == sj && k < j)) ? 1 : 0; }
        if (rank < 16) sel[rank] = j; }
    __syncthreads();
    SoftS ss{NEGF, 0.f, 0.f}, sw{NEGF, 0.f, 0.f};
    for (int s = 0; s < 25; ++s) {
        const bool is_sel = s < 16; const int blk = is_sel ? sel[s] : s - 16;
        for (int idx = tid; idx < 64 * 16; idx += 256) { const int k = idx >> 4, d4 = (idx & 15) * 4, pos = blk * 64 + k; f32x4 kv, vv;
            const int lim = is_sel ? PAST : 512;
            if (pos < lim) { const float* kp = is_sel ? p.cache + ((((size_t)p.page_table[b * NPAGES + (pos >> 7)] * PAGE + (pos & 127)) * 4 + 2) * 2 + h) * 64 : p.state_win + ((((size_t)b * 512 + pos) * 2 + 0) * 2 + h) * 64;
                kv = *(const f32x4*)(kp + d4); vv = *(const f32x4*)(kp + 128 + d4); }
            else { const int ni = min(pos - lim, DEC_T - 1); const size_t o = (size_t)(NPROMPT + b * DEC_T + ni) * 128 + h * 64 + d4; const bf16_t* kb = is_sel ? p.KS : p.KW; const bf16_t* vb = is_sel ? p.VS : p.VW;
                const u32x2 a = *(const u32x2*)(kb + o), c = *(const u32x2*)(vb + o);
                kv = (f32x4){__uint_as_float(a.x << 16), __uint_as_float(a.x & 0xffff0000u), __uint_as_float(a.y << 16), __uint_as_float(a.y & 0xffff0000u)};
                vv = (f32x4){__uint_as_float(c.x << 16), __uint_as_float(c.x & 0xffff0000u), __uint_as_float(c.y << 16), __uint_as_float(c.y & 0xffff0000u)}; }
            Kt[k * 65 + d4] = kv.x; Kt[k * 65 + d4 + 1] = kv.y; Kt[k * 65 + d4 + 2] = kv.z; Kt[k * 65 + d4 + 3] = kv.w; *(LAS f32x4*)(Vt + k * 64 + d4) = vv; }
        __syncthreads();
        const int pos = blk * 64 + lane; bool valid;
        if (is_sel) valid = pos <= tq; else { const int kpos = PAST - 512 + pos, dist = tq - kpos; valid = pos < 520 && dist >= 0 && dist < 512; }
        if (is_sel) tile_step_s(ss, Kt, Vt, qrs + g * 64, ps + g * 64, valid, lane); else tile_step_s(sw, Kt, Vt, qrs + g * 64, ps + g * 64, valid, lane);
    }
    const float oslc = ss.o / fmaxf(ss.l, 1.0f), owin = sw.o / fmaxf(sw.l, 1.0f);
    const float g0 = p.SG[(size_t)r * 24 + hh * 3], g1 = p.SG[(size_t)r * 24 + hh * 3 + 1], g2 = p.SG[(size_t)r * 24 + hh * 3 + 2];
    p.MRG[(size_t)r * 1024 + 512 + hh * 64 + lane] = (bf16_t)(pk2((g0 * ocmp + g1 * oslc + g2 * owin) * bf2f(p.SZB[(size_t)r * 512 + hh * 64 + lane]), 0.f) & 0xffffu);
}
__device__ __forceinline__ void p3_phase(const Params& p, LAS unsigned char* lds) {
    for (int u = blockIdx.x; u < 256; u += gridDim.x) attn_sample_pair(p, lds, u);
    p3_prompt(p, lds);
}

struct EpiMerge {
    static constexpr bool PERM = true, AFTER_DRAIN = false;
    const Params& p;
    __device__ __forceinline__ void operator()(const f32x4 (&acc)[2][2][4][2], const pg8::Unit& u, int wr, int wc, int fr, int fq) const {
#pragma unroll
        for (int ai = 0; ai < 2; ++ai)
#pragma unroll
            for (int m = 0; m < 4; ++m) {
                const int row = u.pm * 256 + ai * 128 + wr * 64 + m * 16 + fr; const float* xr = xrow(p, row); float* yr = p.ypre + (size_t)row * D_MODEL;
#pragma unroll
                for (int bj = 0; bj < 2; ++bj) { const int col = u.pn * 256 + bj * 128 + 32 * wc + 8 * fq;
                    const f32x4 x0 = *(const f32x4*)(xr + col), x1 = *(const f32x4*)(xr + col + 4);
                    *(f32x4*)(yr + col) = x0 + acc[ai][bj][m][0]; *(f32x4*)(yr + col + 4) = x1 + acc[ai][bj][m][1]; }
                asm volatile("" ::: "memory");
            }
    }
};
__device__ __forceinline__ void p5_final(const Params& p) {
    const int lane = threadIdx.x & 63, wave = threadIdx.x >> 6, gw = blockIdx.x * NWAVES + wave, NGW = gridDim.x * NWAVES;
    for (int m = gw; m < NTOK; m += NGW) {
        const f32x4* xr = (const f32x4*)(p.ypre + (size_t)m * D_MODEL) + lane; const f32x4* gr = (const f32x4*)p.final_g + lane; f32x4* o = (f32x4*)(p.out + (size_t)m * D_MODEL) + lane;
        f32x4 v[4]; float s = 0.f;
#pragma unroll
        for (int j = 0; j < 4; ++j) { v[j] = xr[64 * j]; s += (v[j].x * v[j].x + v[j].y * v[j].y) + (v[j].z * v[j].z + v[j].w * v[j].w); }
        const float rs = 1.0f / sqrtf(wave_sum(s) * (1.0f / D_MODEL) + EPS);
#pragma unroll
        for (int j = 0; j < 4; ++j) o[64 * j] = v[j] * rs * gr[64 * j];
    }
}

__global__ void __launch_bounds__(NTHREADS, 2) fwd(Params p) {
    extern __shared__ __attribute__((aligned(16))) unsigned char lds_raw[];
    LAS unsigned char* lds = (LAS unsigned char*)lds_raw;
    const int tid = threadIdx.x;
    for (int u = tid; u < (LDS_BYTES - MISC_OFF) / 4; u += NTHREADS) ((LAS unsigned*)(lds + MISC_OFF))[u] = 0u;
    __syncthreads();
    XcdBarrier bar = xcd_barrier_post(p.ctl + 1024 + p.li * XCD_BAR_WORDS, (volatile LAS unsigned*)(lds + MISC_OFF));
    const int lo = p.lo, hi = p.hi;
#define IN(k) (lo <= (k) && (k) < hi)
#define BOTH(k) (IN(k) && IN((k) + 1))
    if (IN(0)) { p0_prologue(p, lds); if (BOTH(0)) xcd_barrier(bar); }
    if (IN(1)) {
        pg8::Gemm g{p.XN, p.WinT, NTOK, NV, D_MODEL}; pg8::StaticOrder S; S.init(NTOK, NV, gridDim.x, (int)blockIdx.x);
        EpiInProj E{p};
        pg8::gemm_phase<EpiInProj, pg8::StaticOrder, true, true>(lds, g, S, E);
        if (BOTH(1)) xcd_barrier(bar);
    }
    if (IN(2)) { p2_phase(p, lds); if (BOTH(2)) xcd_barrier(bar); }
    if (IN(3)) { p3_phase(p, lds); if (BOTH(3)) xcd_barrier(bar); }
    if (IN(4)) {
        pg8::Gemm g{p.MRG, p.WoutT, NTOK, D_MODEL, D_MODEL}; pg8::StaticOrder S; S.init(NTOK, D_MODEL, gridDim.x, (int)blockIdx.x);
        EpiMerge E{p};
        pg8::gemm_phase<EpiMerge, pg8::StaticOrder, true, true>(lds, g, S, E);
        if (BOTH(4)) xcd_barrier(bar);
    }
    if (IN(5)) p5_final(p);
#undef IN
#undef BOTH
}

__global__ __launch_bounds__(256) void k_conv(Params p) {
    const int r = blockIdx.x, t = threadIdx.x; float* P = p.P + (size_t)r * D_IN;
    for (int c = t; c < 512; c += 256) {
        P[C_U + c] = bf2f(p.U[(size_t)r * 512 + c]); P[C_ZA + c] = bf2f(p.SZA[(size_t)r * 512 + c]); P[C_ZB + c] = bf2f(p.SZB[(size_t)r * 512 + c]);
        P[C_Q + c] = bf2f(p.Q[(size_t)r * 512 + c]) * 8.0f; p.QR1[(size_t)r * 512 + c] = bf2f(p.QR[(size_t)r * 512 + c]) * 8.0f;
        float s = 0.f, q = 0.f; for (int k = 0; k < 8; ++k) { s += p.VST[((size_t)r * 8 + k) * 2]; q += p.VST[((size_t)r * 8 + k) * 2 + 1]; }
        const float mu = s * (1.0f / 512.0f), var = q * (1.0f / 512.0f) - mu * mu, rs = 1.0f / sqrtf(var + EPS);
        const float vn = (bf2f(p.GV[(size_t)r * 512 + c]) - mu) * rs * p.ln_g[c] + p.ln_b[c];
        P[C_V + c] = vn;
    }
    if (t < 128) { const size_t o = (size_t)r * 128 + t; P[C_KC + t] = bf2f(p.KC[o]); P[C_VC + t] = bf2f(p.VC[o]); P[C_KS + t] = bf2f(p.KS[o]); P[C_VS + t] = bf2f(p.VS[o]); P[C_KW + t] = bf2f(p.KW[o]); P[C_VW + t] = bf2f(p.VW[o]); }
    if (t < 24) P[C_G + t] = p.SG[(size_t)r * 24 + t];
}

__global__ __launch_bounds__(256) void k_conv3(Params p) {
    const size_t idx = (size_t)blockIdx.x * 256 + threadIdx.x; const int d = idx & 63; size_t rr = idx >> 6;
    if (rr < 2 * 2048) { const int kv = rr / 2048, row = rr % 2048, seq = row / 128, i = row % 128;
        p.ckp[rr * 64 + d] = kv == 0 ? bf2f(p.CKP[((size_t)seq * 128 + i) * 64 + d]) : bf2f(p.CVTP[((size_t)seq * 64 + d) * 128 + i]); return; }
    rr -= 2 * 2048; if (rr >= 2 * 65536) return;
    { const int kv = rr / 65536, row = rr % 65536, seq = row / 1024, i = row % 1024;
        p.cks[rr * 64 + d] = kv == 0 ? bf2f(p.CKS[((size_t)seq * 1024 + i) * 64 + d]) : bf2f(p.CVTS[((size_t)seq * 64 + d) * 1024 + i]); }
}
__global__ __launch_bounds__(256) void k_conv2(Params p) {
    const size_t e = (size_t)blockIdx.x * 256 + threadIdx.x; const size_t row = e >> 7, c4 = (e & 127) * 4; const size_t i = row * 1024 + 512 + c4; const f32x4 v = *(const f32x4*)(p.mrg + i);
    u32x2 w; w.x = pk2(v.x, v.y); w.y = pk2(v.z, v.w); *(u32x2*)(p.MRG + i) = w;
}

__device__ __forceinline__ float gelu_ref(float x) { const float u = 0.7978845608028654f * (x + 0.044715f * x * x * x); return 0.5f * x * (1.0f + tanhf(u)); }
template <class F> __global__ __launch_bounds__(256) void k_gemm(Params p, int M, int N, int K, F f) {
    __shared__ float As[16][132]; __shared__ float Bs[16][132];
    const int tid = threadIdx.x, lane = tid & 63, wid = tid >> 6, wm = wid >> 1, wn = wid & 1, z = blockIdx.z;
    const int m0 = blockIdx.y * 128, n0 = blockIdx.x * 128;
    f32x4 acc[4][4];
    for (int i = 0; i < 4; ++i) for (int j = 0; j < 4; ++j) acc[i][j] = (f32x4){0.f, 0.f, 0.f, 0.f};
    const int ar = tid >> 1, ak = (tid & 1) * 8, bk = tid >> 4, bn = (tid & 15) * 8;
    for (int k0 = 0; k0 < K; k0 += 16) {
        const float4 a0 = f.la(p, z, m0 + ar, k0 + ak), a1 = f.la(p, z, m0 + ar, k0 + ak + 4);
        const float4 b0 = f.lb(p, z, k0 + bk, n0 + bn, N), b1 = f.lb(p, z, k0 + bk, n0 + bn + 4, N);
        As[ak + 0][ar] = a0.x; As[ak + 1][ar] = a0.y; As[ak + 2][ar] = a0.z; As[ak + 3][ar] = a0.w;
        As[ak + 4][ar] = a1.x; As[ak + 5][ar] = a1.y; As[ak + 6][ar] = a1.z; As[ak + 7][ar] = a1.w;
        *(float4*)&Bs[bk][bn] = b0; *(float4*)&Bs[bk][bn + 4] = b1;
        __syncthreads();
#pragma unroll
        for (int ks = 0; ks < 16; ks += 4) {
            float a[4], b[4];
#pragma unroll
            for (int i = 0; i < 4; ++i) { a[i] = As[ks + (lane >> 4)][wm * 64 + i * 16 + (lane & 15)]; b[i] = Bs[ks + (lane >> 4)][wn * 64 + i * 16 + (lane & 15)]; }
#pragma unroll
            for (int i = 0; i < 4; ++i)
#pragma unroll
                for (int j = 0; j < 4; ++j) acc[i][j] = __builtin_amdgcn_mfma_f32_16x16x4f32(a[i], b[j], acc[i][j], 0, 0, 0);
        }
        __syncthreads();
    }
#pragma unroll
    for (int i = 0; i < 4; ++i)
#pragma unroll
      for (int j = 0; j < 4; ++j)
#pragma unroll
        for (int r = 0; r < 4; ++r) {
        const int row = m0 + wm * 64 + i * 16 + (lane >> 4) * 4 + r, col = n0 + wn * 64 + j * 16 + (lane & 15);
        if (row < M && col < N) f.ep(p, z, row, col, acc[i][j][r]);
    }
}
__device__ __forceinline__ float4 ld4(const float* q) { return *(const float4*)q; }
__device__ __forceinline__ float4 zero4() { return make_float4(0.f, 0.f, 0.f, 0.f); }
struct FMerge { int pad;
    __device__ float4 la(const Params& p, int, int r, int k) const { return ld4(p.mrg + (size_t)r * D_MODEL + k); }
    __device__ float4 lb(const Params& p, int, int k, int n, int) const { return ld4(p.w_out + (size_t)k * D_MODEL + n); }
    __device__ void ep(const Params& p, int, int r, int c, float v) const { p.ypre[(size_t)r * D_MODEL + c] = xrow(p, r)[c] + v; }
};
template <bool SAMPLE> struct FCmp { int pad;
    static constexpr int NB = SAMPLE ? 1024 : 128, NC = SAMPLE ? 1023 : 127;
    __device__ float4 la(const Params& p, int kv, int r, int x) const {
        const int seq = r / NB, i = r % NB, b = seq >> 1, h = seq & 1; if (i >= NC) return zero4();
        const int tok = 16 * i + (x >> 6), d = x & 63; float4 v;
        if (SAMPLE) { const int phys = p.page_table[b * NPAGES + (tok >> 7)], off = tok & 127; v = ld4(p.cache + ((((size_t)phys * PAGE + off) * 4 + kv) * 2 + h) * 64 + d); }
        else v = ld4(p.P + (size_t)(b * SEQ + tok) * D_IN + C_KC + kv * 128 + h * 64 + d);
        const float4 pe = ld4(p.cmp_pos + kv * 2048 + x); v.x += pe.x; v.y += pe.y; v.z += pe.z; v.w += pe.w; return v;
    }
    __device__ float4 lb(const Params& p, int kv, int k, int n, int) const { return ld4(p.w_cmp1 + ((size_t)kv * 2048 + k) * 128 + n); }
    __device__ void ep(const Params& p, int kv, int r, int c, float v) const {
        float* hid = SAMPLE ? p.hids : p.hidp; const int M = SAMPLE ? 65536 : 2048;
        hid[((size_t)kv * M + r) * 128 + c] = gelu_ref(v + p.b_cmp1[kv * 128 + c]);
    }
};
__global__ __launch_bounds__(256) void k_cmp2(Params p, int M, int sample) {
    const size_t idx = (size_t)blockIdx.x * 256 + threadIdx.x; const int d = idx & 63; const size_t rr = idx >> 6; if (rr >= (size_t)2 * M) return;
    const int kv = (int)(rr / M); const float* hid = (sample ? p.hids : p.hidp) + rr * 128; const float* w2 = p.w_cmp2 + (size_t)kv * 128 * 64 + d;
    float s = 0.f; for (int k = 0; k < 128; ++k) s += hid[k] * w2[k * 64];
    (sample ? p.cks : p.ckp)[rr * 64 + d] = s;
}
__global__ __launch_bounds__(256) void k_gmlp(Params p) {
    const int ch = blockIdx.x, g = blockIdx.y, tid = threadIdx.x; __shared__ float vn[128][64];
    const int r0 = ch < 128 ? ch * 128 : NPROMPT + (ch - 128) * DEC_T, T = ch < 128 ? 128 : DEC_T;
    for (int idx = tid; idx < T * 64; idx += 256) vn[idx >> 6][idx & 63] = p.P[(size_t)(r0 + (idx >> 6)) * D_IN + C_V + g * 64 + (idx & 63)];
    __syncthreads();
    for (int idx = tid; idx < T * 64; idx += 256) {
        const int t = idx >> 6, d = idx & 63; const float* w = p.w_s + ((size_t)g * 128 + t) * 128; float acc = 0.f;
        for (int s = 0; s <= t; ++s) acc += w[s] * vn[s][d];
        const float mixed = acc + p.b_s[g * 128 + t]; const float* P = p.P + (size_t)(r0 + t) * D_IN;
        p.mrg[(size_t)(r0 + t) * D_MODEL + g * 64 + d] = P[C_U + g * 64 + d] * mixed * P[C_ZA + g * 64 + d];
    }
}
struct Soft { float m, l, o; };
__device__ __forceinline__ void tile_step(Soft& st, const float (*Kt)[65], const float (*Vt)[64], const float* q, float* ps, bool valid, int lane) {
    float s = 0.f;
#pragma unroll 16
    for (int d = 0; d < 64; ++d) s += q[d] * Kt[lane][d];
    s = valid ? s * SCALE : NEGF;
    const float mn = fmaxf(st.m, wave_max(s)), sc = expf(st.m - mn), pr = valid ? expf(s - mn) : 0.f;
    st.l = st.l * sc + wave_sum(pr); st.m = mn; ps[lane] = pr;
    __syncthreads();
    float o = st.o * sc;
#pragma unroll 16
    for (int k = 0; k < 64; ++k) o += ps[k] * Vt[k][lane];
    st.o = o;
    __syncthreads();
}
template <bool SAMPLE> __global__ __launch_bounds__(256) void k_attn(Params p) {
    constexpr int NC = SAMPLE ? 1023 : 127, NCB = SAMPLE ? 1024 : 128, NS = SAMPLE ? 257 : 32, T = SAMPLE ? DEC_T : SEQ;
    __shared__ float sc[4][NCB]; __shared__ float Kt[64][65]; __shared__ float Vt[64][64]; __shared__ float qs[4][64], qrs[4][64], ps[4][64];
    __shared__ float score[NS + 3]; __shared__ int sel[16];
    const int tid = threadIdx.x, lane = tid & 63, g = tid >> 6;
    const int bid = blockIdx.x, t = bid % T, h = (bid / T) & 1, b = bid / (2 * T);
    const int r = SAMPLE ? NPROMPT + b * DEC_T + t : b * SEQ + t, tq = SAMPLE ? PAST + t : t, seq = b * 2 + h, hh = h * 4 + g;
    const float* Pr = p.P + (size_t)r * D_IN;
    qs[g][lane] = Pr[C_Q + hh * 64 + lane]; qrs[g][lane] = p.QR1[(size_t)r * 512 + hh * 64 + lane];
    __syncthreads();
    const float* CK = (SAMPLE ? p.cks : p.ckp) + (size_t)seq * NCB * 64; const float* CV = CK + (size_t)(SAMPLE ? 65536 : 2048) * 64;
    float mx = NEGF;
    for (int i = lane; i < NC; i += 64) { float s = 0.f; const float* k = CK + (size_t)i * 64; for (int d = 0; d < 64; ++d) s += qs[g][d] * k[d];
        s = (16 * i + 31 <= tq) ? s * SCALE : NEGF; sc[g][i] = s; mx = fmaxf(mx, s); }
    mx = wave_max(mx); float sum = 0.f;
    for (int i = lane; i < NC; i += 64) { const float e = (16 * i + 31 <= tq) ? expf(sc[g][i] - mx) : 0.f; sc[g][i] = e; sum += e; }
    sum = wave_sum(sum); const float inv = 1.0f / fmaxf(sum, 1.0f);
    for (int i = lane; i < NC; i += 64) sc[g][i] *= inv;
    __syncthreads();
    float ocmp = 0.f; for (int i = 0; i < NC; ++i) ocmp += sc[g][i] * CV[(size_t)i * 64 + lane];
    __syncthreads();
    const int tb = tq >> 6;
    for (int j = tid; j < NS; j += 256) { float im = 0.f; const int lo = max(0, 4 * j - 1), hi = min(NC - 1, 4 * j + 3);
        for (int i = lo; i <= hi; ++i) im += (sc[0][i] + sc[1][i]) + (sc[2][i] + sc[3][i]);
        const bool forced = (j == 0) || (j == tb) || (j == tb - 1), valid = j * 64 <= tq; score[j] = forced ? FORCEF : (valid ? im : NEGF); }
    __syncthreads();
    for (int j = tid; j < NS; j += 256) { const float sj = score[j]; int rank = 0; for (int k = 0; k < NS; ++k) { const float sk = score[k]; rank += (sk > sj || (sk == sj && k < j)) ? 1 : 0; }
        if (rank < 16) sel[rank] = j; }
    __syncthreads();
    Soft ss{NEGF, 0.f, 0.f};
    for (int s = 0; s < 16; ++s) {
        const int blk = sel[s];
        for (int idx = tid; idx < 64 * 16; idx += 256) { const int k = idx >> 4, d4 = (idx & 15) * 4, pos = blk * 64 + k; const float *kp, *vp;
            if (SAMPLE) { if (pos < PAST) { const int phys = p.page_table[b * NPAGES + (pos >> 7)], off = pos & 127; kp = p.cache + ((((size_t)phys * PAGE + off) * 4 + 2) * 2 + h) * 64; vp = kp + 128; }
                          else { const int ni = min(pos - PAST, DEC_T - 1); kp = p.P + (size_t)(NPROMPT + b * DEC_T + ni) * D_IN + C_KS + h * 64; vp = kp + 128; } }
            else { kp = p.P + (size_t)(b * SEQ + pos) * D_IN + C_KS + h * 64; vp = kp + 128; }
            const float4 kv = ld4(kp + d4), vv = ld4(vp + d4); Kt[k][d4] = kv.x; Kt[k][d4 + 1] = kv.y; Kt[k][d4 + 2] = kv.z; Kt[k][d4 + 3] = kv.w; *(float4*)&Vt[k][d4] = vv; }
        __syncthreads();
        tile_step(ss, Kt, Vt, qrs[g], ps[g], blk * 64 + lane <= tq, lane);
        __syncthreads();
    }
    const float oslc = ss.o / fmaxf(ss.l, 1.0f);
    Soft sw{NEGF, 0.f, 0.f};
    const int c_lo = SAMPLE ? 0 : max(0, tq - 511) >> 6, c_hi = SAMPLE ? 8 : tq >> 6;
    for (int c = c_lo; c <= c_hi; ++c) {
        for (int idx = tid; idx < 64 * 16; idx += 256) { const int k = idx >> 4, d4 = (idx & 15) * 4, pos = c * 64 + k; const float *kp, *vp;
            if (SAMPLE) { if (pos < 512) { kp = p.state_win + ((((size_t)b * 512 + pos) * 2 + 0) * 2 + h) * 64; vp = kp + 128; }
                          else { const int ni = min(pos - 512, DEC_T - 1); kp = p.P + (size_t)(NPROMPT + b * DEC_T + ni) * D_IN + C_KW + h * 64; vp = kp + 128; } }
            else { kp = p.P + (size_t)(b * SEQ + pos) * D_IN + C_KW + h * 64; vp = kp + 128; }
            const float4 kv = ld4(kp + d4), vv = ld4(vp + d4); Kt[k][d4] = kv.x; Kt[k][d4 + 1] = kv.y; Kt[k][d4 + 2] = kv.z; Kt[k][d4 + 3] = kv.w; *(float4*)&Vt[k][d4] = vv; }
        __syncthreads();
        const int idx = c * 64 + lane; bool valid;
        if (SAMPLE) { const int kpos = PAST - 512 + idx, dist = tq - kpos; valid = idx < 520 && dist >= 0 && dist < 512; }
        else { const int dist = tq - idx; valid = dist >= 0 && dist < 512; }
        tile_step(sw, Kt, Vt, qrs[g], ps[g], valid, lane);
        __syncthreads();
    }
    const float owin = sw.o / fmaxf(sw.l, 1.0f);
    const float g0 = Pr[C_G + hh * 3], g1 = Pr[C_G + hh * 3 + 1], g2 = Pr[C_G + hh * 3 + 2];
    p.mrg[(size_t)r * D_MODEL + 512 + hh * 64 + lane] = (g0 * ocmp + g1 * oslc + g2 * owin) * Pr[C_ZB + hh * 64 + lane];
}
__global__ __launch_bounds__(256) void k_final(Params p) {
    const int r = blockIdx.x, t = threadIdx.x; __shared__ float red[4];
    const float4 v = *(const float4*)(p.ypre + (size_t)r * D_MODEL + t * 4);
    float s = wave_sum(v.x * v.x + v.y * v.y + v.z * v.z + v.w * v.w);
    if ((t & 63) == 0) red[t >> 6] = s; __syncthreads();
    s = red[0] + red[1] + red[2] + red[3];
    const float rs = 1.0f / sqrtf(s * (1.0f / D_MODEL) + EPS); const float4 g = *(const float4*)(p.final_g + t * 4);
    float4 o; o.x = v.x * rs * g.x; o.y = v.y * rs * g.y; o.z = v.z * rs * g.z; o.w = v.w * rs * g.w;
    *(float4*)(p.out + (size_t)r * D_MODEL + t * 4) = o;
}
}

extern "C" void kernel_launch(void* const* d_in, const int* in_sizes, int n_in, void* d_out, int out_size, void* d_ws, size_t ws_size, hipStream_t stream) {
    static int grid = 0;
    if (grid == 0) {
        int dev = 0, cus = 0, per_cu = 0;
        hipGetDevice(&dev); hipDeviceGetAttribute(&cus, hipDeviceAttributeMultiprocessorCount, dev);
        if (hipFuncSetAttribute((const void*)fwd, hipFuncAttributeMaxDynamicSharedMemorySize, LDS_BYTES) != hipSuccess) fprintf(stderr, "hipFuncSetAttribute failed\n");
        if (hipOccupancyMaxActiveBlocksPerMultiprocessor(&per_cu, (const void*)fwd, NTHREADS, LDS_BYTES) != hipSuccess || per_cu < 1) fprintf(stderr, "occupancy query: %d\n", per_cu);
        (void)hipGetLastError();
        grid = cus > 0 ? cus : 256;
    }
    Params p{};
    p.x_prompt = (const float*)d_in[0]; p.x_sample = (const float*)d_in[1]; p.cache = (const float*)d_in[2]; p.state_win = (const float*)d_in[3]; p.page_table = (const int*)d_in[4];
    p.norm_g = (const float*)d_in[5]; p.w_in = (const float*)d_in[6]; p.ln_g = (const float*)d_in[7]; p.ln_b = (const float*)d_in[8]; p.w_s = (const float*)d_in[9]; p.b_s = (const float*)d_in[10];
    p.cmp_pos = (const float*)d_in[11]; p.w_cmp1 = (const float*)d_in[12]; p.b_cmp1 = (const float*)d_in[13]; p.w_cmp2 = (const float*)d_in[14]; p.w_out = (const float*)d_in[15]; p.final_g = (const float*)d_in[16];
    p.out = (float*)d_out;
    unsigned char* w = (unsigned char*)d_ws; size_t o = 0;
    auto take = [&](size_t bytes) { unsigned char* r = w + o; o += (bytes + 255) & ~(size_t)255; return r; };
    p.ctl = (unsigned*)take(1 << 20);
    p.XN = (bf16_t*)take((size_t)NTOK * 1024 * 2); p.WinT = (bf16_t*)take((size_t)NV * 1024 * 2); p.WoutT = (bf16_t*)take((size_t)1024 * 1024 * 2);
    p.W1T = (bf16_t*)take((size_t)2 * 128 * 2048 * 2); p.W2T = (bf16_t*)take((size_t)2 * 64 * 128 * 2); p.WSB = (bf16_t*)take((size_t)8 * 128 * 128 * 2);
    p.U = (bf16_t*)take((size_t)NTOK * 512 * 2); p.GV = (bf16_t*)take((size_t)NTOK * 512 * 2); p.SZA = (bf16_t*)take((size_t)NTOK * 512 * 2); p.Q = (bf16_t*)take((size_t)NTOK * 512 * 2);
    p.QR = (bf16_t*)take((size_t)NTOK * 512 * 2); p.SZB = (bf16_t*)take((size_t)NTOK * 512 * 2); p.MRG = (bf16_t*)take((size_t)NTOK * 1024 * 2);
    p.KC = (bf16_t*)take((size_t)NTOK * 128 * 2); p.VC = (bf16_t*)take((size_t)NTOK * 128 * 2); p.KS = (bf16_t*)take((size_t)NTOK * 128 * 2); p.VS = (bf16_t*)take((size_t)NTOK * 128 * 2);
    p.KW = (bf16_t*)take((size_t)NTOK * 128 * 2); p.VW = (bf16_t*)take((size_t)NTOK * 128 * 2);
    p.CKP = (bf16_t*)take((size_t)16 * 128 * 64 * 2); p.CVTP = (bf16_t*)take((size_t)16 * 128 * 64 * 2); p.CKS = (bf16_t*)take((size_t)64 * 1024 * 64 * 2); p.CVTS = (bf16_t*)take((size_t)64 * 1024 * 64 * 2);
    p.VSTT = (bf16_t*)take((size_t)16 * 64 * SEQ * 2); p.VWTT = (bf16_t*)take((size_t)16 * 64 * SEQ * 2);
    p.VST = (float*)take((size_t)NTOK * 16 * 4); p.SG = (float*)take((size_t)NTOK * 24 * 4); p.ROPE = (float*)take((size_t)2056 * 64 * 4); p.CBP = (float*)take((size_t)2 * 16 * 128 * 4);
    p.P = (float*)take((size_t)NTOK * D_IN * 4); p.QR1 = (float*)take((size_t)NTOK * 512 * 4); p.mrg = (float*)take((size_t)NTOK * 1024 * 4); p.ypre = (float*)take((size_t)NTOK * 1024 * 4);
    p.hidp = (float*)take((size_t)2 * 2048 * 128 * 4); p.hids = (float*)take((size_t)2 * 65536 * 128 * 4); p.ckp = (float*)take((size_t)2 * 2048 * 64 * 4); p.cks = (float*)take((size_t)2 * 65536 * 64 * 4);
    hipMemsetAsync(p.ctl, 0, 1 << 20, stream);
    p.lo = 0; p.hi = 6; p.li = 0; p.pad = 0;
    hipLaunchKernelGGL(fwd, dim3(grid), dim3(NTHREADS), LDS_BYTES, stream, p);
}
```

Measured before the change: 1.088 ms.

## Restructure compression MLP units with software-pipelined token ring and swizzled LDS weights

Rewrites the compressed-block MLP unit so each workgroup processes larger spans (half of a sample sequence in 4 sub-segments, or a full prompt head) with register ring buffers prefetching tokens and W1 slices two steps ahead. It uses an XOR-swizzled LDS weight layout, a K-permuted W1 transpose, and an MFMA-based boundary hidden computation instead of a scalar loop. The sample attention tile loop is also double-buffered through registers so the next K/V tile loads overlap the current tile's compute. Fewer, longer units reduce redundant setup, but they also reduce parallelism across the grid. Debug template knobs (DUMMY, DMODE) and a dummy buffer are added but are not used by default.

```diff
diff --git a/kernel.hip b/kernel.hip
--- a/kernel.hip
+++ b/kernel.hip
@@ -242,7 +242,7 @@
     float* out;
     unsigned* ctl;
     bf16_t *XN, *WinT, *WoutT, *W1T, *W2T, *WSB, *U, *GV, *SZA, *Q, *QR, *KC, *VC, *KS, *VS, *KW, *VW, *SZB, *MRG;
-    bf16_t *CKP, *CVTP, *CKS, *CVTS, *VSTT, *VWTT;
+    bf16_t *CKP, *CVTP, *CKS, *CVTS, *VSTT, *VWTT, *DUM;
     float *VST, *SG, *ROPE, *CBP;
     float *P, *QR1, *mrg, *ypre, *hidp, *hids, *ckp, *cks;
     int lo, hi, li, pad;
@@ -277,7 +277,7 @@
     return gi == 0 ? C_G : -1;
 }
 
-__device__ __forceinline__ void tr_item(const float* src, int ld_src, bf16_t* dst, int ld_dst, LAS float* scr, int lane) {
+template <bool PERMK = false> __device__ __forceinline__ void tr_item(const float* src, int ld_src, bf16_t* dst, int ld_dst, LAS float* scr, int lane) {
     if (src) {
 #pragma unroll 8
         for (int i = 0; i < 32; ++i) { const int kk = 2 * i + (lane >> 5); scr[kk * 33 + (lane & 31)] = src[(size_t)kk * ld_src + (lane & 31)]; }
@@ -287,7 +287,10 @@
 #pragma unroll
     for (int j = 0; j < 4; ++j) { const int n = (lane >> 3) + 8 * j; const LAS float* s = scr + (8 * c) * 33 + n;
         u32x4 o = (u32x4){0u, 0u, 0u, 0u};
-        if (src) { o.x = pk2(s[0 * 33], s[1 * 33]); o.y = pk2(s[2 * 33], s[3 * 33]); o.z = pk2(s[4 * 33], s[5 * 33]); o.w = pk2(s[6 * 33], s[7 * 33]); }
+        if (src && PERMK) {
+            const LAS float* t = scr + (32 * (c >> 2) + 4 * (c & 3)) * 33 + n;
+            o.x = pk2(t[0 * 33], t[1 * 33]); o.y = pk2(t[2 * 33], t[3 * 33]); o.z = pk2(t[16 * 33], t[17 * 33]); o.w = pk2(t[18 * 33], t[19 * 33]); }
+        else if (src) { o.x = pk2(s[0 * 33], s[1 * 33]); o.y = pk2(s[2 * 33], s[3 * 33]); o.z = pk2(s[4 * 33], s[5 * 33]); o.w = pk2(s[6 * 33], s[7 * 33]); }
         *(u32x4*)(dst + (size_t)n * ld_dst + 8 * c) = o; }
     asm volatile("s_waitcnt lgkmcnt(0)" ::: "memory");
 }
@@ -315,7 +318,7 @@
         if (r < I_OUT) { const int kb = r / 32, ng = r % 32; tr_item(p.w_out + (size_t)(64 * kb) * D_MODEL + 32 * ng, D_MODEL, p.WoutT + (size_t)(32 * ng) * D_MODEL + 64 * kb, D_MODEL, scr, lane); continue; }
         r -= I_OUT;
         if (r < I_W1) { const int kv = r / 128, kb = (r % 128) / 4, ng = r % 4;
-            tr_item(p.w_cmp1 + ((size_t)kv * 2048 + 64 * kb) * 128 + 32 * ng, 128, p.W1T + ((size_t)kv * 128 + 32 * ng) * 2048 + 64 * kb, 2048, scr, lane); continue; }
+            tr_item<true>(p.w_cmp1 + ((size_t)kv * 2048 + 64 * kb) * 128 + 32 * ng, 128, p.W1T + ((size_t)kv * 128 + 32 * ng) * 2048 + 64 * kb, 2048, scr, lane); continue; }
         r -= I_W1;
         { const int kv = r / 4, kb = (r % 4) / 2, ng = r % 2;
             tr_item(p.w_cmp2 + ((size_t)kv * 128 + 64 * kb) * 64 + 32 * ng, 64, p.W2T + ((size_t)kv * 64 + 32 * ng) * 128 + 64 * kb, 128, scr, lane); }
@@ -469,122 +472,142 @@
         for (int s = 0; s < 8; ++s) if (s <= t) m += w[s] * vn[s];
         p.MRG[(size_t)r * 1024 + c] = (bf16_t)(pk2(bf2f(p.U[(size_t)r * 512 + c]) * m * bf2f(p.SZA[(size_t)r * 512 + c]), 0.f) & 0xffffu); }
 }
-template <bool SAMPLE> __device__ __forceinline__ void compress_unit(const Params& p, LAS unsigned char* lds, int unit) {
-    constexpr int BROW = 144;
+template <bool SAMPLE, bool DUMMY = false, int DMODE = 0> __device__ __forceinline__ void compress_unit(const Params& p, LAS unsigned char* lds, int unit) {
+    constexpr int BROW = 128, NSUB = SAMPLE ? 4 : 1;
     int tid_ = threadIdx.x; asm volatile("" : "+v"(tid_));
     const int tid = tid_, lane = tid & 63, wave = __builtin_amdgcn_readfirstlane(tid >> 6), c = lane & 15, q = lane >> 4;
-    int b, kv, h, quarter = 0;
-    if (SAMPLE) { quarter = unit & 3; h = (unit >> 2) & 1; kv = (unit >> 3) & 1; b = unit >> 4; } else { kv = unit & 1; b = unit >> 1; h = wave >> 2; }
-    const int sq0 = SAMPLE ? 256 * quarter + 32 * wave : 32 * (wave & 3);
-    LAS unsigned char* Bb = lds; LAS float* XB = (LAS float*)(lds + 73728); LAS float* FX = XB + 8 * 128; LAS float* RED = FX + 128; LAS float* CB = RED + 512;
+    int b, kv, h, half = 0;
+    if (SAMPLE) { half = unit & 1; h = (unit >> 1) & 1; kv = (unit >> 2) & 1; b = unit >> 3; } else { h = unit & 1; kv = (unit >> 1) & 1; b = unit >> 2; }
+    LAS unsigned char* Bb = lds; LAS float* XB = (LAS float*)(lds + 73728); LAS float* NXT = XB + 8 * 128; LAS float* RED = NXT + 128; LAS float* CB = RED + 1024;
     __syncthreads();
     if (tid < 128) { float s = p.b_cmp1[kv * 128 + tid];
 #pragma unroll
         for (int k = 0; k < 16; ++k) s += p.CBP[(kv * 16 + k) * 128 + tid];
         CB[tid] = s; }
-    const float* fbase[2]; const bf16_t* hbase[2];
-#pragma unroll
-    for (int st = 0; st < 2; ++st) { const int tok0 = 16 * (sq0 + 16 * st + c);
-        if (SAMPLE) { const int phys = p.page_table[b * NPAGES + (tok0 >> 7)]; fbase[st] = p.cache + ((((size_t)phys * PAGE + (tok0 & 127)) * 4 + kv) * 2 + h) * 64 + 8 * q; hbase[st] = nullptr; }
-        else { hbase[st] = (kv ? p.VC : p.KC) + (size_t)(b * SEQ + tok0) * 128 + h * 64 + 8 * q; fbase[st] = nullptr; } }
-#define LOADA(ks_, f_) do { const int toff_ = (ks_) >> 1, dh_ = ((ks_) & 1) * 32; _Pragma("unroll") for (int st = 0; st < 2; ++st) { \
-        if (SAMPLE) { const f32x4 a_ = *(const f32x4*)(fbase[st] + toff_ * 512 + dh_), b_ = *(const f32x4*)(fbase[st] + toff_ * 512 + dh_ + 4); \
-            u32x4 w_; w_.x = pk2(a_.x, a_.y); w_.y = pk2(a_.z, a_.w); w_.z = pk2(b_.x, b_.y); w_.w = pk2(b_.z, b_.w); f_[st] = __builtin_bit_cast(bf16x8, w_); } \
-        else f_[st] = *(const bf16x8*)(hbase[st] + toff_ * 128 + dh_); } } while (0)
-    const int n0 = tid >> 3, wpart = tid & 7; const bf16_t* wsrc0 = p.W1T + ((size_t)kv * 128 + n0) * 2048 + wpart * 8; const int wdst0 = n0 * BROW + wpart * 16;
+    if (SAMPLE && half == 0) {
+        const int tok0 = 16 * 512; const int phys = p.page_table[b * NPAGES + (tok0 >> 7)];
+        const float* sb = p.cache + ((((size_t)phys * PAGE + (tok0 & 127)) * 4 + kv) * 2 + h) * 64 + 4 * q;
+        const bf16_t* wb = p.W1T + ((size_t)kv * 128 + c) * 2048 + 1024 + 8 * q;
+        f32x4 ax[8];
+#pragma unroll
+        for (int nt = 0; nt < 8; ++nt) ax[nt] = (f32x4){0.f, 0.f, 0.f, 0.f};
+#pragma unroll
+        for (int ksl = 0; ksl < 4; ++ksl) { const int ks = wave * 4 + ksl, T = ks >> 1, e = ks & 1;
+            const f32x4 a0 = *(const f32x4*)(sb + T * 512 + 32 * e), a1 = *(const f32x4*)(sb + T * 512 + 32 * e + 16);
+            u32x4 w; w.x = pk2(a0.x, a0.y); w.y = pk2(a0.z, a0.w); w.z = pk2(a1.x, a1.y); w.w = pk2(a1.z, a1.w); const bf16x8 af = __builtin_bit_cast(bf16x8, w);
+#pragma unroll
+            for (int nt = 0; nt < 8; ++nt) { const bf16x8 wf = *(const bf16x8*)(wb + (size_t)(16 * nt) * 2048 + 32 * ks); ax[nt] = __builtin_amdgcn_mfma_f32_16x16x32_bf16(wf, af, ax[nt], 0, 0, 0); } }
+        if (c == 0) {
+#pragma unroll
+            for (int nt = 0; nt < 8; ++nt)
+#pragma unroll
+                for (int r = 0; r < 4; ++r) RED[wave * 128 + 16 * nt + 4 * q + r] = ax[nt][r]; }
+        __syncthreads();
+        if (tid < 128) { float s8 = 0.f;
+#pragma unroll
+            for (int w8 = 0; w8 < 8; ++w8) s8 += RED[w8 * 128 + tid];
+            NXT[tid] = s8; }
+    }
+    const int n0 = tid >> 3, wpart = tid & 7; const bf16_t* wsrc0 = p.W1T + ((size_t)kv * 128 + n0) * 2048 + wpart * 8; const int wdst0 = n0 * BROW + ((wpart ^ ((n0 >> 1) & 7)) * 16);
 #define WSRC(j) (wsrc0 + ((j) & 1) * (64 * 2048) + ((j) >> 1) * 1024)
 #define WDST(j) (wdst0 + (j) * (64 * BROW))
-    u32x4 wreg[4];
-#pragma unroll
-    for (int j = 0; j < 4; ++j) wreg[j] = *(const u32x4*)(WSRC(j));
-#pragma unroll
-    for (int j = 0; j < 4; ++j) *(LAS u32x4*)(Bb + WDST(j)) = wreg[j];
-    f32x4 acc[2][16];
-#pragma unroll
-    for (int st = 0; st < 2; ++st)
-#pragma unroll
-        for (int nt = 0; nt < 16; ++nt) acc[st][nt] = (f32x4){0.f, 0.f, 0.f, 0.f};
-    bf16x8 af[2], an[2]; LOADA(0, af);
-    __syncthreads();
-    for (int s = 0; s < 16; ++s) {
-        if (s < 15) {
-#pragma unroll
-            for (int j = 0; j < 4; ++j) wreg[j] = *(const u32x4*)(WSRC(j) + 64 * (s + 1)); }
-        LAS unsigned char* buf = Bb + (s & 1) * (256 * BROW);
-#pragma unroll
-        for (int kk = 0; kk < 2; ++kk) { const int ks = 2 * s + kk;
-            if (ks < 31) LOADA(ks + 1, an);
-#pragma unroll
-            for (int ng = 0; ng < 4; ++ng) {
-                bf16x8 wf[4];
-#pragma unroll
-                for (int k = 0; k < 4; ++k) wf[k] = *(const LAS bf16x8*)(buf + (16 * (4 * ng + k) + c) * BROW + (kk * 32 + 8 * q) * 2);
-#pragma unroll
-                for (int k = 0; k < 4; ++k) { acc[0][4 * ng + k] = __builtin_amdgcn_mfma_f32_16x16x32_bf16(wf[k], af[0], acc[0][4 * ng + k], 0, 0, 0);
-                    acc[1][4 * ng + k] = __builtin_amdgcn_mfma_f32_16x16x32_bf16(wf[k], af[1], acc[1][4 * ng + k], 0, 0, 0); }
-                asm volatile("" ::: "memory");
+    f32x4 ring[2][4]; u32x2 hring[2][4]; u32x4 wring[2][4];
+    const float* fb = nullptr; const bf16_t* hb = nullptr;
+#define SEGBASE(sub_) do { const int sq_ = (SAMPLE ? 512 * half + 128 * (sub_) : 0) + 16 * wave + c, tok0_ = 16 * sq_; \
+        if (SAMPLE) fb = p.cache + ((((size_t)p.page_table[b * NPAGES + (DUMMY ? 0 : (tok0_ >> 7))] * PAGE + (DUMMY ? c : (tok0_ & 127))) * 4 + kv) * 2 + h) * 64 + 4 * q; \
+        else hb = (kv ? p.VC : p.KC) + (size_t)(b * SEQ + tok0_) * 128 + h * 64 + 4 * q; } while (0)
+#define LOADTOK(slot_, T_) do { _Pragma("unroll") for (int i_ = 0; i_ < 4; ++i_) { \
+        if (SAMPLE) ring[slot_][i_] = *(const f32x4*)(fb + (T_) * 512 + 16 * i_); else hring[slot_][i_] = *(const u32x2*)(hb + (T_) * 128 + 16 * i_); } } while (0)
+#define LOADW(slot_, S_) do { _Pragma("unroll") for (int j_ = 0; j_ < 4; ++j_) wring[slot_][j_] = *(const u32x4*)(WSRC(j_) + 64 * (S_)); } while (0)
+#define STOREW(slot_, bufi_) do { LAS unsigned char* nb_ = Bb + (bufi_) * (256 * BROW); _Pragma("unroll") for (int j_ = 0; j_ < 4; ++j_) *(LAS u32x4*)(nb_ + WDST(j_)) = wring[slot_][j_]; } while (0)
+    SEGBASE(NSUB - 1);
+    LOADW(0, 0); LOADTOK(0, 0); LOADW(1, 1); LOADTOK(1, 1);
+    __syncthreads();
+    STOREW(0, 0); LOADW(0, 2);
+    __syncthreads();
+#pragma unroll 1
+    for (int sub = NSUB - 1; sub >= 0; --sub) {
+        f32x4 acc[16];
+#pragma unroll
+        for (int nt = 0; nt < 16; ++nt) acc[nt] = (f32x4){0.f, 0.f, 0.f, 0.f};
+#pragma unroll 1
+        for (int T4 = 0; T4 < (DMODE == 1 ? 0 : 16); T4 += 4) {
+#pragma unroll
+            for (int tt = 0; tt < 4; ++tt) { const int T = T4 + tt;
+                bf16x8 af[2];
+#pragma unroll
+                for (int e = 0; e < 2; ++e) { u32x4 w;
+                    if (SAMPLE) { const f32x4 a = ring[tt & 1][2 * e], d = ring[tt & 1][2 * e + 1]; w.x = pk2(a.x, a.y); w.y = pk2(a.z, a.w); w.z = pk2(d.x, d.y); w.w = pk2(d.z, d.w); }
+                    else { w.x = hring[tt & 1][2 * e].x; w.y = hring[tt & 1][2 * e].y; w.z = hring[tt & 1][2 * e + 1].x; w.w = hring[tt & 1][2 * e + 1].y; }
+                    af[e] = __builtin_bit_cast(bf16x8, w); }
+                if (T + 2 < 16) LOADTOK(tt & 1, T + 2);
+                else if (sub > 0) { if (T == 14) SEGBASE(sub - 1); LOADTOK(tt & 1, T + 2 - 16); }
+                const LAS unsigned char* buf = Bb + (T & 1) * (256 * BROW) + c * BROW;
+                const int sw = (c >> 1) & 7;
+                bf16x8 wr[8];
+#define LDW1(i_) wr[(i_) & 7] = *(const LAS bf16x8*)(buf + (16 * ((i_) & 15)) * BROW + (((4 * ((i_) >> 4) + q) ^ sw) * 16))
+#define MMW1(i_) acc[(i_) & 15] = __builtin_amdgcn_mfma_f32_16x16x32_bf16(wr[(i_) & 7], af[(i_) >> 4], acc[(i_) & 15], 0, 0, 0)
+                __builtin_amdgcn_sched_barrier(0);
+#pragma unroll
+                for (int i = 0; i < 8; ++i) LDW1(i);
+                __builtin_amdgcn_sched_barrier(0);
+#pragma unroll
+                for (int i = 0; i < 32; ++i) { MMW1(i); if (i + 8 < 32) LDW1(i + 8); __builtin_amdgcn_sched_barrier(0); }
+#undef LDW1
+#undef MMW1
+                if (T < 15 || sub > 0) { STOREW((tt + 1) & 1, (T + 1) & 1); if (T + 3 < 16 || sub > 0) LOADW((tt + 1) & 1, (T + 3) & 15); }
+                __syncthreads();
             }
-            af[0] = an[0]; af[1] = an[1]; }
-        if (s < 15) { LAS unsigned char* nb = Bb + ((s + 1) & 1) * (256 * BROW);
-#pragma unroll
-            for (int j = 0; j < 4; ++j) *(LAS u32x4*)(nb + WDST(j)) = wreg[j]; }
-        __syncthreads();
-    }
-#undef LOADA
+        }
+        if (DMODE == 2) { __syncthreads(); continue; }
+        int lane_e = lane; asm volatile("" : "+v"(lane_e)); const int c = lane_e & 15, q = lane_e >> 4;
+        if (c == 0) {
+#pragma unroll
+            for (int nt = 0; nt < 8; ++nt)
+#pragma unroll
+                for (int r = 0; r < 4; ++r) XB[wave * 128 + 16 * nt + 4 * q + r] = acc[8 + nt][r]; }
+        __syncthreads();
+        const LAS float* nxt = (wave < 7) ? XB + (wave + 1) * 128 : NXT;
+        f32x4 o2[4];
+#pragma unroll
+        for (int dt = 0; dt < 4; ++dt) o2[dt] = (f32x4){0.f, 0.f, 0.f, 0.f};
+#pragma unroll
+        for (int k2 = 0; k2 < 4; ++k2) {
+            float hv[8];
+#pragma unroll
+            for (int j = 0; j < 8; ++j) { const int nt = 2 * k2 + (j >> 2), r = j & 3, hid = 16 * nt + 4 * q + r;
+                float sh = __shfl(acc[8 + nt][r], (lane_e + 1) & 63); if (c == 15) sh = nxt[hid];
+                hv[j] = gelu_fast(acc[nt][r] + sh + CB[hid]); }
+            u32x4 hw; hw.x = pk2(hv[0], hv[1]); hw.y = pk2(hv[2], hv[3]); hw.z = pk2(hv[4], hv[5]); hw.w = pk2(hv[6], hv[7]); const bf16x8 hf = __builtin_bit_cast(bf16x8, hw);
+#pragma unroll
+            for (int dt = 0; dt < 4; ++dt) { const bf16_t* w2 = p.W2T + ((size_t)kv * 64 + 16 * dt + c) * 128 + 32 * k2 + 4 * q;
+                const u32x2 lo = *(const u32x2*)w2, hi = *(const u32x2*)(w2 + 16); u32x4 w; w.x = lo.x; w.y = lo.y; w.z = hi.x; w.w = hi.y;
+                o2[dt] = __builtin_amdgcn_mfma_f32_16x16x32_bf16(__builtin_bit_cast(bf16x8, w), hf, o2[dt], 0, 0, 0); }
+        }
+        constexpr int NK = SAMPLE ? 1024 : 128, NC = SAMPLE ? 1023 : 127; const int seq = b * 2 + h;
+        { const int i = (SAMPLE ? 512 * half + 128 * sub : 0) + 16 * wave + c; if (i < NC) {
+#pragma unroll
+            for (int dt = 0; dt < 4; ++dt) { const int d = 16 * dt + 4 * q;
+                if (kv == 0) { u32x2 w; w.x = pk2(o2[dt][0], o2[dt][1]); w.y = pk2(o2[dt][2], o2[dt][3]); *(u32x2*)((DUMMY ? p.DUM : (SAMPLE ? p.CKS : p.CKP)) + ((size_t)seq * NK + i) * 64 + d) = w; }
+                else { bf16_t* vt = (DUMMY ? p.DUM : (SAMPLE ? p.CVTS : p.CVTP)) + ((size_t)seq * 64 + d) * NK + i;
+#pragma unroll
+                    for (int r = 0; r < 4; ++r) vt[(size_t)r * NK] = (bf16_t)(pk2(o2[dt][r], 0.f) & 0xffffu); } } } }
+        __syncthreads();
+        if (tid < 128) NXT[tid] = XB[tid];
+    }
 #undef WSRC
 #undef WDST
-    if (c == 0) {
-#pragma unroll
-        for (int nt = 0; nt < 8; ++nt)
-#pragma unroll
-            for (int r = 0; r < 4; ++r) XB[wave * 128 + 16 * nt + 4 * q + r] = acc[0][8 + nt][r]; }
-    if (SAMPLE && quarter < 3) {
-        const int hid = tid & 127, part = tid >> 7, tok0 = 16 * (256 * (quarter + 1)); const int phys = p.page_table[b * NPAGES + (tok0 >> 7)];
-        const float* sb = p.cache + ((((size_t)phys * PAGE + (tok0 & 127)) * 4 + kv) * 2 + h) * 64; const float* w1 = p.w_cmp1 + ((size_t)kv * 2048 + 1024) * 128 + hid; float s = 0.f;
-        for (int x = part * 256; x < part * 256 + 256; ++x) s += sb[(x >> 6) * 512 + (x & 63)] * w1[(size_t)x * 128];
-        RED[tid] = s; }
-    __syncthreads();
-    if (SAMPLE && quarter < 3 && tid < 128) FX[tid] = (RED[tid] + RED[128 + tid]) + (RED[256 + tid] + RED[384 + tid]);
-    __syncthreads();
-    const LAS float* nxt = (wave < 7) ? XB + (wave + 1) * 128 : FX;
-    f32x4 o2[2][4];
-#pragma unroll
-    for (int st = 0; st < 2; ++st)
-#pragma unroll
-        for (int dt = 0; dt < 4; ++dt) o2[st][dt] = (f32x4){0.f, 0.f, 0.f, 0.f};
-#pragma unroll
-    for (int k2 = 0; k2 < 4; ++k2) {
-        bf16x8 hf[2];
-#pragma unroll
-        for (int st = 0; st < 2; ++st) { float hv[8];
-#pragma unroll
-            for (int j = 0; j < 8; ++j) { const int nt = 2 * k2 + (j >> 2), r = j & 3, hid = 16 * nt + 4 * q + r;
-                float sh = __shfl(acc[st][8 + nt][r], (lane + 1) & 63); const float bnd0 = __shfl(acc[1][8 + nt][r], (lane - 15) & 63);
-                if (c == 15) sh = (st == 0) ? bnd0 : nxt[hid];
-                hv[j] = gelu_fast(acc[st][nt][r] + sh + CB[hid]); }
-            u32x4 w; w.x = pk2(hv[0], hv[1]); w.y = pk2(hv[2], hv[3]); w.z = pk2(hv[4], hv[5]); w.w = pk2(hv[6], hv[7]); hf[st] = __builtin_bit_cast(bf16x8, w); }
-#pragma unroll
-        for (int dt = 0; dt < 4; ++dt) { const bf16_t* w2 = p.W2T + ((size_t)kv * 64 + 16 * dt + c) * 128 + 32 * k2 + 4 * q;
-            const u32x2 lo = *(const u32x2*)w2, hi = *(const u32x2*)(w2 + 16); u32x4 w; w.x = lo.x; w.y = lo.y; w.z = hi.x; w.w = hi.y; const bf16x8 wf = __builtin_bit_cast(bf16x8, w);
-            o2[0][dt] = __builtin_amdgcn_mfma_f32_16x16x32_bf16(wf, hf[0], o2[0][dt], 0, 0, 0);
-            o2[1][dt] = __builtin_amdgcn_mfma_f32_16x16x32_bf16(wf, hf[1], o2[1][dt], 0, 0, 0); }
-    }
-    constexpr int NK = SAMPLE ? 1024 : 128, NC = SAMPLE ? 1023 : 127; const int seq = b * 2 + h;
-#pragma unroll
-    for (int st = 0; st < 2; ++st) { const int i = sq0 + 16 * st + c; if (i < NC) {
-#pragma unroll
-        for (int dt = 0; dt < 4; ++dt) { const int d = 16 * dt + 4 * q;
-            if (kv == 0) { u32x2 w; w.x = pk2(o2[st][dt][0], o2[st][dt][1]); w.y = pk2(o2[st][dt][2], o2[st][dt][3]); *(u32x2*)((SAMPLE ? p.CKS : p.CKP) + ((size_t)seq * NK + i) * 64 + d) = w; }
-            else { bf16_t* vt = (SAMPLE ? p.CVTS : p.CVTP) + ((size_t)seq * 64 + d) * NK + i;
-#pragma unroll
-                for (int r = 0; r < 4; ++r) vt[(size_t)r * NK] = (bf16_t)(pk2(o2[st][dt][r], 0.f) & 0xffffu); } } } }
+#undef SEGBASE
+#undef LOADTOK
+#undef LOADW
+#undef STOREW
 }
 __device__ __forceinline__ void p2_phase(const Params& p, LAS unsigned char* lds) {
-    for (int u = blockIdx.x; u < 1584; u += gridDim.x) {
-        if (u < 512) compress_unit<true>(p, lds, u);
-        else if (u < 528) compress_unit<false>(p, lds, u - 512);
-        else if (u < 1552) gmlp_unit(p, lds, u - 528);
-        else gmlp_sample_unit(p, u - 1552);
+    for (int u = blockIdx.x; u < 1344; u += gridDim.x) {
+        if (u < 256) compress_unit<true>(p, lds, u);
+        else if (u < 288) compress_unit<false>(p, lds, u - 256);
+        else if (u < 1312) gmlp_unit(p, lds, u - 288);
+        else gmlp_sample_unit(p, u - 1312);
     }
 }
 
@@ -806,22 +829,29 @@
         if (rank < 16) sel[rank] = j; }
     __syncthreads();
     SoftS ss{NEGF, 0.f, 0.f}, sw{NEGF, 0.f, 0.f};
+    f32x4 kreg[4], vreg[4];
+#define TILE_LOAD(s_) do { const bool is_sel_ = (s_) < 16; const int blk_ = is_sel_ ? sel[(s_)] : (s_) - 16, lim_ = is_sel_ ? PAST : 512; \
+        _Pragma("unroll") for (int it_ = 0; it_ < 4; ++it_) { const int idx_ = tid + 256 * it_, k_ = idx_ >> 4, d4_ = (idx_ & 15) * 4, pos_ = blk_ * 64 + k_; \
+            if (pos_ < lim_) { const float* kp_ = is_sel_ ? p.cache + ((((size_t)p.page_table[b * NPAGES + (pos_ >> 7)] * PAGE + (pos_ & 127)) * 4 + 2) * 2 + h) * 64 : p.state_win + ((((size_t)b * 512 + pos_) * 2 + 0) * 2 + h) * 64; \
+                kreg[it_] = *(const f32x4*)(kp_ + d4_); vreg[it_] = *(const f32x4*)(kp_ + 128 + d4_); } \
+            else { const int ni_ = min(pos_ - lim_, DEC_T - 1); const size_t o_ = (size_t)(NPROMPT + b * DEC_T + ni_) * 128 + h * 64 + d4_; const bf16_t* kb_ = is_sel_ ? p.KS : p.KW; const bf16_t* vb_ = is_sel_ ? p.VS : p.VW; \
+                const u32x2 a_ = *(const u32x2*)(kb_ + o_), c_ = *(const u32x2*)(vb_ + o_); \
+                kreg[it_] = (f32x4){__uint_as_float(a_.x << 16), __uint_as_float(a_.x & 0xffff0000u), __uint_as_float(a_.y << 16), __uint_as_float(a_.y & 0xffff0000u)}; \
+                vreg[it_] = (f32x4){__uint_as_float(c_.x << 16), __uint_as_float(c_.x & 0xffff0000u), __uint_as_float(c_.y << 16), __uint_as_float(c_.y & 0xffff0000u)}; } } } while (0)
+    TILE_LOAD(0);
+#pragma unroll 1
     for (int s = 0; s < 25; ++s) {
         const bool is_sel = s < 16; const int blk = is_sel ? sel[s] : s - 16;
-        for (int idx = tid; idx < 64 * 16; idx += 256) { const int k = idx >> 4, d4 = (idx & 15) * 4, pos = blk * 64 + k; f32x4 kv, vv;
-            const int lim = is_sel ? PAST : 512;
-            if (pos < lim) { const float* kp = is_sel ? p.cache + ((((size_t)p.page_table[b * NPAGES + (pos >> 7)] * PAGE + (pos & 127)) * 4 + 2) * 2 + h) * 64 : p.state_win + ((((size_t)b * 512 + pos) * 2 + 0) * 2 + h) * 64;
-                kv = *(const f32x4*)(kp + d4); vv = *(const f32x4*)(kp + 128 + d4); }
-            else { const int ni = min(pos - lim, DEC_T - 1); const size_t o = (size_t)(NPROMPT + b * DEC_T + ni) * 128 + h * 64 + d4; const bf16_t* kb = is_sel ? p.KS : p.KW; const bf16_t* vb = is_sel ? p.VS : p.VW;
-                const u32x2 a = *(const u32x2*)(kb + o), c = *(const u32x2*)(vb + o);
-                kv = (f32x4){__uint_as_float(a.x << 16), __uint_as_float(a.x & 0xffff0000u), __uint_as_float(a.y << 16), __uint_as_float(a.y & 0xffff0000u)};
-                vv = (f32x4){__uint_as_float(c.x << 16), __uint_as_float(c.x & 0xffff0000u), __uint_as_float(c.y << 16), __uint_as_float(c.y & 0xffff0000u)}; }
-            Kt[k * 65 + d4] = kv.x; Kt[k * 65 + d4 + 1] = kv.y; Kt[k * 65 + d4 + 2] = kv.z; Kt[k * 65 + d4 + 3] = kv.w; *(LAS f32x4*)(Vt + k * 64 + d4) = vv; }
-        __syncthreads();
+#pragma unroll
+        for (int it = 0; it < 4; ++it) { const int idx = tid + 256 * it, k = idx >> 4, d4 = (idx & 15) * 4;
+            Kt[k * 65 + d4] = kreg[it].x; Kt[k * 65 + d4 + 1] = kreg[it].y; Kt[k * 65 + d4 + 2] = kreg[it].z; Kt[k * 65 + d4 + 3] = kreg[it].w; *(LAS f32x4*)(Vt + k * 64 + d4) = vreg[it]; }
+        __syncthreads();
+        if (s < 24) TILE_LOAD(s + 1);
         const int pos = blk * 64 + lane; bool valid;
         if (is_sel) valid = pos <= tq; else { const int kpos = PAST - 512 + pos, dist = tq - kpos; valid = pos < 520 && dist >= 0 && dist < 512; }
         if (is_sel) tile_step_s(ss, Kt, Vt, qrs + g * 64, ps + g * 64, valid, lane); else tile_step_s(sw, Kt, Vt, qrs + g * 64, ps + g * 64, valid, lane);
     }
+#undef TILE_LOAD
     const float oslc = ss.o / fmaxf(ss.l, 1.0f), owin = sw.o / fmaxf(sw.l, 1.0f);
     const float g0 = p.SG[(size_t)r * 24 + hh * 3], g1 = p.SG[(size_t)r * 24 + hh * 3 + 1], g2 = p.SG[(size_t)r * 24 + hh * 3 + 2];
     p.MRG[(size_t)r * 1024 + 512 + hh * 64 + lane] = (bf16_t)(pk2((g0 * ocmp + g1 * oslc + g2 * owin) * bf2f(p.SZB[(size_t)r * 512 + hh * 64 + lane]), 0.f) & 0xffffu);
@@ -1108,6 +1138,7 @@
     p.KC = (bf16_t*)take((size_t)NTOK * 128 * 2); p.VC = (bf16_t*)take((size_t)NTOK * 128 * 2); p.KS = (bf16_t*)take((size_t)NTOK * 128 * 2); p.VS = (bf16_t*)take((size_t)NTOK * 128 * 2);
     p.KW = (bf16_t*)take((size_t)NTOK * 128 * 2); p.VW = (bf16_t*)take((size_t)NTOK * 128 * 2);
     p.CKP = (bf16_t*)take((size_t)16 * 128 * 64 * 2); p.CVTP = (bf16_t*)take((size_t)16 * 128 * 64 * 2); p.CKS = (bf16_t*)take((size_t)64 * 1024 * 64 * 2); p.CVTS = (bf16_t*)take((size_t)64 * 1024 * 64 * 2);
+    p.DUM = (bf16_t*)take((size_t)64 * 1024 * 64 * 2);
     p.VSTT = (bf16_t*)take((size_t)16 * 64 * SEQ * 2); p.VWTT = (bf16_t*)take((size_t)16 * 64 * SEQ * 2);
     p.VST = (float*)take((size_t)NTOK * 16 * 4); p.SG = (float*)take((size_t)NTOK * 24 * 4); p.ROPE = (float*)take((size_t)2056 * 64 * 4); p.CBP = (float*)take((size_t)2 * 16 * 128 * 4);
     p.P = (float*)take((size_t)NTOK * D_IN * 4); p.QR1 = (float*)take((size_t)NTOK * 512 * 4); p.mrg = (float*)take((size_t)NTOK * 1024 * 4); p.ypre = (float*)take((size_t)NTOK * 1024 * 4);
```

New measurement: 896.8 us. 17.6% less time.
